# Kernel optimization log

Measured on AMD Instinct MI355X. Metric: run time of the kernel, lower is better.

Reference implementation:

```python
"""Hybrid decoder trunk: DEPTH post-norm (DeepNorm) layers with adaLN conditioning.

Each layer applies two conditioned sub-layers:
  1. a parallel-branch token mixer (Griffin/Hawk-style gated merge) with
     A) causal sliding-window grouped-query attention (window 128) with learned
        per-head attention sinks, ALiBi distance penalty, in banded blocks;
     B) causal dilated sliding-window attention (LongNet mixture of dilations),
        head groups (128,1),(512,4),(2048,16), keys gathered by stride, group
        outputs mixed by their softmax denominators;
     both branches read one combined input projection, are lifted to D_MODEL,
     merged by per-channel sigmoid gates and passed through one output projection;
  2. a dense SwiGLU FFN.
  x <- LayerNorm(alpha * x + gate_c * sublayer(x * (1 + scale_c) + shift_c)).

Inputs: x (BATCH, SEQ, D_MODEL), c (BATCH, D_MODEL), per-layer parameters stacked
over a leading DEPTH axis. Output: (BATCH, SEQ, D_MODEL).
"""
import jax, jax.numpy as jnp
from jax import lax
import numpy as np

D_MODEL = 1024
BATCH = 2
SEQ = 16384
DEPTH = 4

HEAD_DIM = 64
A_Q_HEADS = 8
A_KV_HEADS = 2
A_WINDOW = 128
B_GROUPS = ((128, 1), (512, 4), (2048, 16))
B_HEADS_PER_GROUP = 4
B_HEADS = B_HEADS_PER_GROUP * len(B_GROUPS)
N_ATTN_HEADS = A_Q_HEADS + B_HEADS
BLOCK = 128
A_Q_W = A_Q_HEADS * HEAD_DIM
A_KV_W = A_KV_HEADS * HEAD_DIM
B_W = B_HEADS * HEAD_DIM
B_OUT_W = B_HEADS_PER_GROUP * HEAD_DIM
IN_SPLITS = (A_Q_W, A_KV_W, A_KV_W, B_W, B_W, B_W, D_MODEL, D_MODEL)
IN_W = sum(IN_SPLITS)
D_FF = ((8 * D_MODEL + 3 * 256 - 1) // (3 * 256)) * 256
DN_ALPHA = (2 * DEPTH) ** 0.25
DN_BETA = (8 * DEPTH) ** -0.25
LN_EPS = 1e-5
NEG_INF = -1e30


def layer_norm(x, g, b):
    xf = x.astype(jnp.float32)
    mu = xf.mean(-1, keepdims=True)
    var = jnp.square(xf - mu).mean(-1, keepdims=True)
    y = (xf - mu) * lax.rsqrt(var + LN_EPS)
    return (y * g.astype(jnp.float32) + b.astype(jnp.float32)).astype(x.dtype)


def alibi_slopes(n):
    return jnp.exp2(-8.0 * jnp.arange(1, n + 1, dtype=jnp.float32) / n)


def banded_attention(q, k, v, slopes, max_dist, stride, sinks=None):
    """Causal banded attention: query t sees keys s with 0 <= t-s <= max_dist.
    q: (b, L, H, dh); k, v: (b, L, Hkv, dh); slopes: (H,); ALiBi penalty uses the
    real token distance (t-s)*stride. Optional per-head sink logits (H,) join the
    softmax denominator. Returns o (b, L, H, dh) and log-denominator lse (b, L, H)."""
    bt, L, H, dh = q.shape
    hkv = k.shape[2]
    G = H // hkv
    nb = -(-L // BLOCK)
    Lp = nb * BLOCK
    q = jnp.pad(q, ((0, 0), (0, Lp - L), (0, 0), (0, 0)))
    kv_pad = ((0, 0), (BLOCK, Lp - L), (0, 0), (0, 0))
    k = jnp.pad(k, kv_pad).reshape(bt, nb + 1, BLOCK, hkv, dh)
    v = jnp.pad(v, kv_pad).reshape(bt, nb + 1, BLOCK, hkv, dh)
    kw = jnp.concatenate([k[:, :-1], k[:, 1:]], axis=2)
    vw = jnp.concatenate([v[:, :-1], v[:, 1:]], axis=2)
    qb = q.reshape(bt, nb, BLOCK, hkv, G, dh)
    s = jnp.einsum('bnqhgd,bnshd->bnhgqs', qb, kw,
                   preferred_element_type=jnp.float32) * (dh ** -0.5)
    qi = jnp.arange(BLOCK)[:, None]
    sj = jnp.arange(2 * BLOCK)[None, :]
    dist = qi + BLOCK - sj
    kpos = jnp.arange(nb)[:, None] * BLOCK + jnp.arange(2 * BLOCK)[None, :] - BLOCK
    valid = ((dist >= 0) & (dist <= max_dist))[None] & (kpos >= 0)[:, None, :]
    bias = -(slopes.astype(jnp.float32).reshape(hkv, G, 1, 1)
             * (dist * stride).astype(jnp.float32))
    s = jnp.where(valid[None, :, None, None], s + bias, NEG_INF)
    m = s.max(-1)
    if sinks is not None:
        sink = sinks.astype(jnp.float32).reshape(1, 1, hkv, G, 1)
        m = jnp.maximum(m, sink)
    e = jnp.exp(s - m[..., None])
    den = e.sum(-1)
    if sinks is not None:
        den = den + jnp.exp(sink - m)
    lse = m + jnp.log(den)
    p = (e / den[..., None]).astype(v.dtype)
    o = jnp.einsum('bnhgqs,bnshd->bnqhgd', p, vw).reshape(bt, Lp, H, dh)[:, :L]
    lse = lse.transpose(0, 1, 4, 2, 3).reshape(bt, Lp, H)[:, :L]
    return o, lse


def dilated_group(q, k, v, slopes, window, dilation):
    """Query t attends to t, t-d, t-2d, ... down to t-window (keys gathered by
    stride d): fold the sequence into d residue classes, then band of window/d."""
    b, S, h, dh = q.shape
    n = S // dilation

    def fold(t):
        return t.reshape(b, n, dilation, h, dh).transpose(0, 2, 1, 3, 4).reshape(b * dilation, n, h, dh)

    o, lse = banded_attention(fold(q), fold(k), fold(v), slopes, window // dilation, dilation)
    o = o.reshape(b, dilation, n, h, dh).transpose(0, 2, 1, 3, 4).reshape(b, S, h, dh)
    lse = lse.reshape(b, dilation, n, h).transpose(0, 2, 1, 3).reshape(b, S, h)
    return o, lse


def token_mixer(u, w_in, sinks, w_a, w_b, w_o):
    b, S, _ = u.shape
    idx = list(np.cumsum(IN_SPLITS)[:-1])
    qa, ka, va, qb, kb, vb, ga, gb = jnp.split(u @ w_in, idx, axis=-1)
    slopes = alibi_slopes(N_ATTN_HEADS)
    ya, _ = banded_attention(qa.reshape(b, S, A_Q_HEADS, HEAD_DIM),
                             ka.reshape(b, S, A_KV_HEADS, HEAD_DIM),
                             va.reshape(b, S, A_KV_HEADS, HEAD_DIM),
                             slopes[:A_Q_HEADS], A_WINDOW - 1, 1, sinks)
    ya = ya.reshape(b, S, A_Q_W)
    gshape = (b, S, len(B_GROUPS), B_HEADS_PER_GROUP, HEAD_DIM)
    qb, kb, vb = qb.reshape(gshape), kb.reshape(gshape), vb.reshape(gshape)
    outs, lses = [], []
    for g, (window, dilation) in enumerate(B_GROUPS):
        lo = A_Q_HEADS + g * B_HEADS_PER_GROUP
        o, l = dilated_group(qb[:, :, g], kb[:, :, g], vb[:, :, g],
                             slopes[lo:lo + B_HEADS_PER_GROUP], window, dilation)
        outs.append(o)
        lses.append(l)
    wts = jax.nn.softmax(jnp.stack(lses), axis=0)
    yb = (jnp.stack(outs) * wts[..., None].astype(u.dtype)).sum(0).reshape(b, S, B_OUT_W)
    merged = jax.nn.sigmoid(ga) * (ya @ w_a) + jax.nn.sigmoid(gb) * (yb @ w_b)
    return merged @ w_o


def swiglu(u, w_gate, w_up, w_down):
    return (jax.nn.silu(u @ w_gate) * (u @ w_up)) @ w_down


def setup_inputs(seed: int = 0) -> dict:
    key = jax.random.key(seed)
    ks = jax.random.split(key, 20)
    nrm = lambda k, shape, s: jax.random.normal(k, shape, jnp.float32) * s
    L, D = DEPTH, D_MODEL
    return {
        "x": nrm(ks[0], (BATCH, SEQ, D), 1.0),
        "c": nrm(ks[1], (BATCH, D), 1.0),
        "w_ada": nrm(ks[2], (L, D, 6 * D), 0.5 * D ** -0.5),
        "b_ada": nrm(ks[3], (L, 6 * D), 0.02),
        "w_in": nrm(ks[4], (L, D, IN_W), D ** -0.5),
        "sinks": nrm(ks[5], (L, A_Q_HEADS), 0.5),
        "w_a": nrm(ks[6], (L, A_Q_W, D), A_Q_W ** -0.5),
        "w_b": nrm(ks[7], (L, B_OUT_W, D), B_OUT_W ** -0.5),
        "w_o": nrm(ks[8], (L, D, D), DN_BETA * D ** -0.5),
        "ln1_g": 1.0 + nrm(ks[9], (L, D), 0.02),
        "ln1_b": nrm(ks[10], (L, D), 0.02),
        "w_gate": nrm(ks[11], (L, D, D_FF), D ** -0.5),
        "w_up": nrm(ks[12], (L, D, D_FF), D ** -0.5),
        "w_down": nrm(ks[13], (L, D_FF, D), DN_BETA * D_FF ** -0.5),
        "ln2_g": 1.0 + nrm(ks[14], (L, D), 0.02),
        "ln2_b": nrm(ks[15], (L, D), 0.02),
    }


def reference(x, c, w_ada, b_ada, w_in, sinks, w_a, w_b, w_o, ln1_g, ln1_b,
              w_gate, w_up, w_down, ln2_g, ln2_b):
    sc = jax.nn.silu(c)
    for l in range(DEPTH):
        mod = (sc @ w_ada[l] + b_ada[l])[:, None, :]
        sh1, s1, g1, sh2, s2, g2 = jnp.split(mod, 6, axis=-1)
        u = x * (1 + s1) + sh1
        x = layer_norm(DN_ALPHA * x + g1 * token_mixer(u, w_in[l], sinks[l], w_a[l], w_b[l], w_o[l]),
                       ln1_g[l], ln1_b[l])
        u = x * (1 + s2) + sh2
        x = layer_norm(DN_ALPHA * x + g2 * swiglu(u, w_gate[l], w_up[l], w_down[l]),
                       ln2_g[l], ln2_b[l])
    return x
```

## Files before the change

kernel.hip:

```cpp
#include <hip/hip_runtime.h>
#include <hip/hip_cooperative_groups.h>
#include <cstdio>
#include <cstdint>
namespace cg = cooperative_groups;

constexpr int BATCH = 2, SEQ = 16384, DM = 1024, DEPTH = 4, NTOK = BATCH * SEQ;
constexpr int INW = 5120, DFF = 2816, NGU = 2 * DFF;
constexpr int QA_OFF = 0, KA_OFF = 512, VA_OFF = 640, QB_OFF = 768, KB_OFF = 1536, VB_OFF = 2304, GA_OFF = 3072, GB_OFF = 4096;
constexpr float LN_EPS = 1e-5f;
constexpr float DN_ALPHA = 1.681792830507429f;
constexpr float LOG2E = 1.4426950408889634f;
constexpr float QSCALE = 0.125f * LOG2E;

namespace pg8 {
#define PG8_LAS __attribute__((address_space(3)))
typedef unsigned short bf16_t;
typedef short bf16x8 __attribute__((ext_vector_type(8)));
typedef float f32x4 __attribute__((ext_vector_type(4)));
typedef unsigned u32x4 __attribute__((ext_vector_type(4)));
constexpr int BM = 256, BK = 64, HALF = 128, HTB = HALF * BK * 2  , STAGE_BYTES = 8 * HTB, NXCD = 8, WGM = 8;

__host__ __device__ __forceinline__ int lds_byte(int r, int c) { const int st = (r >> 4) * 2 + (c >> 5), rr = r & 15, cc = c & 31, ob = rr * 64 + cc * 2; return st * 1024 + (ob ^ (((ob >> 9) & 1) << 5)); }
__host__ __device__ __forceinline__ void stage_rc(int b, int& R, int& C) { const int st = b / 1024, sb = b % 1024, swz = sb ^ (((sb >> 9) & 1) << 5); R = (st >> 1) * 16 + swz / 64; C = (st & 1) * 32 + (swz % 64) / 2; }
__host__ __device__ __forceinline__ int perm32(int rho) { const int n = rho >> 4, i = rho & 15; return 8 * (i >> 2) + 4 * n + (i & 3); }

struct Unit { int pm, pn; };
struct Gemm { const bf16_t* A; const bf16_t* Bt; int M, N, K; };

struct StaticOrder {
    int nM, nN, nwg, G, c;
    __host__ __device__ void init(int M, int N, int G_, int c_) { nM = M / BM; nN = N / BM; nwg = nM * nN; G = G_; c = c_; }
    __host__ __device__ bool next(int i, Unit& u) const {
        const long L = (long)i * G + c; if (L >= nwg) return false;
        int wgid = (int)L; { const int q = nwg / NXCD, r = nwg % NXCD, xcd = wgid % NXCD, off = wgid / NXCD; wgid = (xcd < r ? xcd * (q + 1) : r * (q + 1) + (xcd - r) * q) + off; }
        const int nig = WGM * nN, gid = wgid / nig, fm = gid * WGM, gsz = (nM - fm) < WGM ? (nM - fm) : WGM;
        u.pm = fm + ((wgid % nig) % gsz); u.pn = (wgid % nig) / gsz; return true;
    }
    __device__ __forceinline__ void a_ready(const Unit&) const {}
    __device__ __forceinline__ void done(const Unit&) const {}
};

__device__ __forceinline__ unsigned cvt_pk_bf16(float lo, float hi) { unsigned r; asm volatile("v_cvt_pk_bf16_f32 %0, %1, %2" : "=v"(r) : "v"(lo), "v"(hi)); return r; }
__device__ __forceinline__ float bf_lo(unsigned w) { return __uint_as_float(w << 16); }
__device__ __forceinline__ float bf_hi(unsigned w) { return __uint_as_float(w & 0xffff0000u); }
__device__ __forceinline__ float fast_sigmoid(float v) { return __builtin_amdgcn_rcpf(1.0f + __builtin_amdgcn_exp2f(-v * 1.4426950408889634f)); }

struct EpiIn {
    static constexpr bool PERM = true, AFTER_DRAIN = false;
    bf16_t* O; float qscale;
    __device__ __forceinline__ void operator()(const f32x4 (&acc)[2][2][4][2], const Unit& u, int wr, int wc, int fr, int fq) const {
        const int row0 = u.pm * BM + wr * 64 + fr, col0 = u.pn * BM + wc * 32 + 8 * fq;
        const int mode = (u.pn <= 1 || (u.pn >= 3 && u.pn <= 5)) ? 1 : (u.pn >= 12 ? 2 : 0);
#pragma unroll
        for (int ai = 0; ai < 2; ++ai)
#pragma unroll
            for (int m = 0; m < 4; ++m) { bf16_t* rowp = O + (size_t)(row0 + ai * HALF + m * 16) * 5120 + col0;
#pragma unroll
                for (int bj = 0; bj < 2; ++bj) { f32x4 v0 = acc[ai][bj][m][0], v1 = acc[ai][bj][m][1];
                    if (mode == 1) { v0 = v0 * qscale; v1 = v1 * qscale; }
                    else if (mode == 2) {
#pragma unroll
                        for (int e = 0; e < 4; ++e) { v0[e] = fast_sigmoid(v0[e]); v1[e] = fast_sigmoid(v1[e]); } }
                    u32x4 w; w.x = cvt_pk_bf16(v0[0], v0[1]); w.y = cvt_pk_bf16(v0[2], v0[3]); w.z = cvt_pk_bf16(v1[0], v1[1]); w.w = cvt_pk_bf16(v1[2], v1[3]);
                    *(u32x4*)(rowp + bj * HALF) = w; } }
    }
};
template <bool ACCUM> struct EpiGate {
    static constexpr bool PERM = true, AFTER_DRAIN = false;
    bf16_t* O; const bf16_t* G; int goff;
    __device__ __forceinline__ void operator()(const f32x4 (&acc)[2][2][4][2], const Unit& u, int wr, int wc, int fr, int fq) const {
        const int row0 = u.pm * BM + wr * 64 + fr, col0 = u.pn * BM + wc * 32 + 8 * fq;
#pragma unroll
        for (int ai = 0; ai < 2; ++ai)
#pragma unroll
            for (int m = 0; m < 4; ++m) { const size_t row = (size_t)(row0 + ai * HALF + m * 16); bf16_t* rowp = O + row * 1024 + col0; const bf16_t* gp = G + row * 5120 + goff + col0;
#pragma unroll
                for (int bj = 0; bj < 2; ++bj) { const f32x4 v0 = acc[ai][bj][m][0], v1 = acc[ai][bj][m][1];
                    const u32x4 g = *(const u32x4*)(gp + bj * HALF);
                    float o[8];
                    o[0] = bf_lo(g.x) * v0[0]; o[1] = bf_hi(g.x) * v0[1]; o[2] = bf_lo(g.y) * v0[2]; o[3] = bf_hi(g.y) * v0[3];
                    o[4] = bf_lo(g.z) * v1[0]; o[5] = bf_hi(g.z) * v1[1]; o[6] = bf_lo(g.w) * v1[2]; o[7] = bf_hi(g.w) * v1[3];
                    if (ACCUM) { const u32x4 p = *(const u32x4*)(rowp + bj * HALF);
                        o[0] += bf_lo(p.x); o[1] += bf_hi(p.x); o[2] += bf_lo(p.y); o[3] += bf_hi(p.y); o[4] += bf_lo(p.z); o[5] += bf_hi(p.z); o[6] += bf_lo(p.w); o[7] += bf_hi(p.w); }
                    u32x4 w; w.x = cvt_pk_bf16(o[0], o[1]); w.y = cvt_pk_bf16(o[2], o[3]); w.z = cvt_pk_bf16(o[4], o[5]); w.w = cvt_pk_bf16(o[6], o[7]);
                    *(u32x4*)(rowp + bj * HALF) = w; }
                asm volatile("" ::: "memory"); }
    }
};
struct EpiRes {
    static constexpr bool PERM = false, AFTER_DRAIN = false;
    const float* xres; float* z; const float* gmod0; const float* gmod1; float alpha;
    __device__ __forceinline__ void operator()(const f32x4 (&acc)[2][2][4][2], const Unit& u, int wr, int wc, int fr, int fq) const {
        const int row0 = u.pm * BM + wr * 64 + fr, col0 = u.pn * BM + wc * 32 + 4 * fq;
        const float* gm = (u.pm < 64) ? gmod0 : gmod1;
        f32x4 gv[2][2];
#pragma unroll
        for (int bj = 0; bj < 2; ++bj)
#pragma unroll
            for (int n = 0; n < 2; ++n) gv[bj][n] = *(const f32x4*)(gm + col0 + bj * HALF + n * 16);
#pragma unroll
        for (int ai = 0; ai < 2; ++ai)
#pragma unroll
            for (int m = 0; m < 4; ++m) { const size_t off = (size_t)(row0 + ai * HALF + m * 16) * 1024 + col0;
#pragma unroll
                for (int bj = 0; bj < 2; ++bj)
#pragma unroll
                    for (int n = 0; n < 2; ++n) { const f32x4 xv = *(const f32x4*)(xres + off + bj * HALF + n * 16);
                        *(f32x4*)(z + off + bj * HALF + n * 16) = xv * alpha + gv[bj][n] * acc[ai][bj][m][n]; } }
    }
};
struct EpiSwiGLU {
    static constexpr bool PERM = true, AFTER_DRAIN = false;
    bf16_t* O;
    __device__ __forceinline__ void operator()(const f32x4 (&acc)[2][2][4][2], const Unit& u, int wr, int wc, int fr, int fq) const {
        const int row0 = u.pm * BM + wr * 64 + fr, col0 = u.pn * HALF + wc * 32 + 8 * fq;
#pragma unroll
        for (int ai = 0; ai < 2; ++ai)
#pragma unroll
            for (int m = 0; m < 4; ++m) { bf16_t* rowp = O + (size_t)(row0 + ai * HALF + m * 16) * 2816 + col0;
                float o[8];
#pragma unroll
                for (int n = 0; n < 2; ++n)
#pragma unroll
                    for (int e = 0; e < 4; ++e) { const float g = acc[ai][0][m][n][e], up = acc[ai][1][m][n][e]; o[4 * n + e] = g * fast_sigmoid(g) * up; }
                u32x4 w; w.x = cvt_pk_bf16(o[0], o[1]); w.y = cvt_pk_bf16(o[2], o[3]); w.z = cvt_pk_bf16(o[4], o[5]); w.w = cvt_pk_bf16(o[6], o[7]);
                *(u32x4*)(rowp) = w; }
    }
};

template <class Epi, class Sched, bool ALIGN_EPI = false, bool SP2 = false>
__device__ __forceinline__ void gemm_phase(PG8_LAS unsigned char* lds, const Gemm g, const Sched& S, const Epi& E) {
    int tid_ = threadIdx.x; asm volatile("" : "+v"(tid_)); const int tid = tid_, wid = __builtin_amdgcn_readfirstlane(tid >> 6), lane = tid & 63, wr = wid >> 2, wc = wid & 3, fr = lane & 15, fq = lane >> 4;
    const int K = g.K, nt = K / BK;
    unsigned voffA[2], voffB[2];
#pragma unroll
    for (int i = 0; i < 2; ++i) { int R, C; stage_rc(tid * 16 + i * 8192, R, C); const int Rb = Epi::PERM ? ((R & ~31) + perm32(R & 31)) : R;
        voffA[i] = (unsigned)(R * K + C) * 2u; voffB[i] = (unsigned)(Rb * K + C) * 2u; }
    const size_t kstep = (size_t)(BK * 2);
    const size_t hstep = (size_t)HALF * K * 2;
    const size_t tstep = 2 * hstep;
    const unsigned ldsw = (unsigned)wid * 1024u;
    const int aoff = lds_byte(wr * 64 + fr, fq * 8), boff = lds_byte(wc * 32 + fr, fq * 8);
#define PG8_SA(b, h) (((b) * 2 + (h)) * HTB)
#define PG8_SB(b, h) ((4 + (b) * 2 + (h)) * HTB)
#define PG8_STAGE(bufoff, gbase, voff) do { _Pragma("unroll") for (int _i = 0; _i < 2; ++_i) \
        __builtin_amdgcn_global_load_lds((const unsigned*)((const char*)(gbase) + (voff)[_i]), (PG8_LAS unsigned*)(lds + (bufoff) + ldsw + _i * 8192), 16, 0, 0); } while (0)
#define PG8_LDA(dst, b, h) do { _Pragma("unroll") for (int m = 0; m < 4; ++m) _Pragma("unroll") for (int k = 0; k < 2; ++k) dst[m][k] = *(const PG8_LAS bf16x8*)(lds + PG8_SA(b, h) + aoff + m * 2048 + k * 1024); } while (0)
#define PG8_LDB(dst, b, h) do { _Pragma("unroll") for (int n = 0; n < 2; ++n) _Pragma("unroll") for (int k = 0; k < 2; ++k) dst[n][k] = *(const PG8_LAS bf16x8*)(lds + PG8_SB(b, h) + boff + n * 2048 + k * 1024); } while (0)
#define PG8_MMA(ai, bj, At, Bt) do { __builtin_amdgcn_s_setprio(1); _Pragma("unroll") for (int m = 0; m < 4; ++m) _Pragma("unroll") for (int n = 0; n < 2; ++n) _Pragma("unroll") for (int k = 0; k < 2; ++k) \
        acc[ai][bj][m][n] = __builtin_amdgcn_mfma_f32_16x16x32_bf16(Bt[n][k], At[m][k], acc[ai][bj][m][n], 0, 0, 0); __builtin_amdgcn_s_setprio(0); } while (0)
#define PG8_WAIT_V(n) asm volatile("s_waitcnt vmcnt(" #n ")" ::: "memory")
#define PG8_WAIT_L(n) asm volatile("s_waitcnt lgkmcnt(" #n ")" ::: "memory")
#define PG8_BAR __builtin_amdgcn_s_barrier()
#define PG8_SCHED __builtin_amdgcn_sched_barrier(0)
    Unit cur, nxt; int ui = 0;
    if (!S.next(0, cur)) return;
    f32x4 acc[2][2][4][2];
#pragma unroll
    for (int a = 0; a < 2; ++a)
#pragma unroll
        for (int b = 0; b < 2; ++b)
#pragma unroll
            for (int m = 0; m < 4; ++m)
#pragma unroll
                for (int n = 0; n < 2; ++n) acc[a][b][m][n] = (f32x4){0.f, 0.f, 0.f, 0.f};
    bf16x8 At[4][2], B0[2][2], B1[2][2];
    const char* cA = (const char*)g.A + (size_t)cur.pm * tstep; const char* cB = (const char*)g.Bt + (size_t)cur.pn * tstep;
    S.a_ready(cur);
    if constexpr (SP2) {
        PG8_STAGE(PG8_SB(0, 0), cB, voffB); PG8_STAGE(PG8_SB(0, 1), cB + hstep, voffB); PG8_STAGE(PG8_SA(0, 0), cA, voffA); PG8_STAGE(PG8_SA(0, 1), cA + hstep, voffA);
        if (wr == 1) PG8_BAR;
        PG8_WAIT_V(2); PG8_BAR;
        PG8_STAGE(PG8_SB(1, 0), cB + kstep, voffB); PG8_STAGE(PG8_SA(1, 0), cA + kstep, voffA); PG8_STAGE(PG8_SB(1, 1), cB + hstep + kstep, voffB);
        PG8_WAIT_V(6); PG8_BAR;
    } else {
        PG8_STAGE(PG8_SB(0, 0), cB, voffB); PG8_STAGE(PG8_SA(0, 0), cA, voffA); PG8_STAGE(PG8_SB(0, 1), cB + hstep, voffB); PG8_STAGE(PG8_SA(0, 1), cA + hstep, voffA);
        if (wr == 1) PG8_BAR;
        PG8_WAIT_V(4); PG8_BAR;
        PG8_STAGE(PG8_SB(1, 0), cB + kstep, voffB); PG8_STAGE(PG8_SA(1, 0), cA + kstep, voffA); PG8_STAGE(PG8_SB(1, 1), cB + hstep + kstep, voffB);
        PG8_WAIT_V(6); PG8_BAR;
    }
    for (;;) {
        const bool has_next = S.next(ui + 1, nxt);
        const char* nA = has_next ? (const char*)g.A + (size_t)nxt.pm * tstep : cA; const char* nB = has_next ? (const char*)g.Bt + (size_t)nxt.pn * tstep : cB;
        for (int t = 0; t < nt; t += 2) {
            const bool last = (t == nt - 2);
            const char* a1 = cA + (size_t)(t + 1) * kstep;
            const char* a2 = last ? nA : cA + (size_t)(t + 2) * kstep; const char* b2 = last ? nB : cB + (size_t)(t + 2) * kstep;
            const char* a3 = a2 + kstep; const char* b3 = b2 + kstep;
            if (last && has_next) S.a_ready(nxt);
            if constexpr (SP2) {
            PG8_LDB(B0, 0, 0); PG8_LDB(B1, 0, 1); PG8_SCHED; PG8_LDA(At, 0, 0); PG8_STAGE(PG8_SA(1, 1), a1 + hstep, voffA);
            PG8_WAIT_V(8); PG8_WAIT_L(0); PG8_BAR; PG8_MMA(0, 0, At, B0); PG8_MMA(0, 1, At, B1); PG8_BAR; PG8_SCHED;
            PG8_LDA(At, 0, 1); PG8_STAGE(PG8_SB(0, 0), b2, voffB); PG8_STAGE(PG8_SB(0, 1), b2 + hstep, voffB); PG8_STAGE(PG8_SA(0, 0), a2, voffA);
            PG8_WAIT_V(8); PG8_WAIT_L(0); PG8_BAR; PG8_MMA(1, 0, At, B0); PG8_MMA(1, 1, At, B1); PG8_BAR; PG8_SCHED;
            PG8_LDB(B0, 1, 0); PG8_LDB(B1, 1, 1); PG8_SCHED; PG8_LDA(At, 1, 0); PG8_STAGE(PG8_SA(0, 1), a2 + hstep, voffA);
            PG8_WAIT_V(8); PG8_WAIT_L(0); PG8_BAR; PG8_MMA(0, 0, At, B0); PG8_MMA(0, 1, At, B1); PG8_BAR; PG8_SCHED;
            PG8_LDA(At, 1, 1); PG8_STAGE(PG8_SB(1, 0), b3, voffB); PG8_STAGE(PG8_SB(1, 1), b3 + hstep, voffB); PG8_STAGE(PG8_SA(1, 0), a3, voffA);
            PG8_WAIT_V(8); PG8_WAIT_L(0); PG8_BAR; PG8_MMA(1, 0, At, B0); PG8_MMA(1, 1, At, B1); PG8_BAR; PG8_SCHED;
            } else {
            PG8_LDB(B0, 0, 0); PG8_SCHED; PG8_LDA(At, 0, 0); PG8_STAGE(PG8_SA(1, 1), a1 + hstep, voffA);
            PG8_WAIT_L(8); PG8_BAR; PG8_WAIT_L(0); PG8_MMA(0, 0, At, B0); PG8_BAR; PG8_SCHED;
            PG8_LDB(B1, 0, 1); PG8_STAGE(PG8_SB(0, 0), b2, voffB);
            PG8_BAR; PG8_WAIT_L(0); PG8_MMA(0, 1, At, B1); PG8_BAR;
            PG8_LDA(At, 0, 1); PG8_STAGE(PG8_SA(0, 0), a2, voffA);
            PG8_BAR; PG8_WAIT_L(0); PG8_MMA(1, 0, At, B0); PG8_BAR; PG8_SCHED;
            PG8_STAGE(PG8_SB(0, 1), b2 + hstep, voffB);
            PG8_WAIT_V(6); PG8_BAR; PG8_MMA(1, 1, At, B1); PG8_BAR;
            PG8_LDB(B0, 1, 0); PG8_SCHED; PG8_LDA(At, 1, 0); PG8_STAGE(PG8_SA(0, 1), a2 + hstep, voffA);
            PG8_WAIT_L(8); PG8_BAR; PG8_WAIT_L(0); PG8_MMA(0, 0, At, B0); PG8_BAR; PG8_SCHED;
            PG8_LDB(B1, 1, 1); PG8_STAGE(PG8_SB(1, 0), b3, voffB);
            PG8_BAR; PG8_WAIT_L(0); PG8_MMA(0, 1, At, B1); PG8_BAR;
            PG8_LDA(At, 1, 1); PG8_STAGE(PG8_SA(1, 0), a3, voffA);
            PG8_BAR; PG8_WAIT_L(0); PG8_MMA(1, 0, At, B0); PG8_BAR; PG8_SCHED;
            PG8_STAGE(PG8_SB(1, 1), b3 + hstep, voffB);
            PG8_WAIT_V(6); PG8_BAR; PG8_MMA(1, 1, At, B1); PG8_BAR;
            }
        }
        if constexpr (ALIGN_EPI) { if (wr == 0) PG8_BAR; }
        if constexpr (!Epi::AFTER_DRAIN) { E(acc, cur, wr, wc, fr, fq); S.done(cur); }
        if (!has_next) break;
#pragma unroll
        for (int a = 0; a < 2; ++a)
#pragma unroll
            for (int b = 0; b < 2; ++b)
#pragma unroll
                for (int m = 0; m < 4; ++m)
#pragma unroll
                    for (int n = 0; n < 2; ++n) acc[a][b][m][n] = (f32x4){0.f, 0.f, 0.f, 0.f};
        cur = nxt; cA = nA; cB = nB; ++ui;
        if constexpr (ALIGN_EPI) { if (wr == 1) PG8_BAR; }
    }
    PG8_WAIT_V(0);
    if constexpr (!ALIGN_EPI) { if (wr == 0) PG8_BAR; }
    PG8_BAR;
    if constexpr (Epi::AFTER_DRAIN) { E.fused(acc, cur, wr, wc, fr, fq, lds, wid, lane); S.done(cur); }
#undef PG8_SA
#undef PG8_SB
#undef PG8_STAGE
#undef PG8_LDA
#undef PG8_LDB
#undef PG8_MMA
#undef PG8_WAIT_V
#undef PG8_WAIT_L
#undef PG8_BAR
#undef PG8_SCHED
}
}

#define LAS __attribute__((address_space(3)))
typedef unsigned short bf16;
typedef unsigned v4u __attribute__((ext_vector_type(4)));
typedef unsigned v2u __attribute__((ext_vector_type(2)));
typedef float f32x4 __attribute__((ext_vector_type(4)));
typedef float f32x16 __attribute__((ext_vector_type(16)));
typedef short bf16x8 __attribute__((ext_vector_type(8)));
typedef short v4i16_t __attribute__((ext_vector_type(4)));
using pg8::cvt_pk_bf16; using pg8::bf_lo; using pg8::bf_hi;

#define XB_TMO      128
#define XB_XCNT(j)  (256  + 64 * (j))
#define XB_XSUB(j)  (1280 + 64 * (j))
#define XB_XGEN(j)  (2304 + 64 * (j))
#define XB_TOP      3328
#define XB_TOPGEN   3392
#define XCD_BAR_WORDS 3456
#define XB_SPIN_CAP (1u << 18)

__device__ __forceinline__ unsigned xb_ld(unsigned* p)              { return __hip_atomic_load(p, __ATOMIC_RELAXED, __HIP_MEMORY_SCOPE_AGENT); }
__device__ __forceinline__ unsigned xb_add(unsigned* p, unsigned v) { return __hip_atomic_fetch_add(p, v, __ATOMIC_RELAXED, __HIP_MEMORY_SCOPE_AGENT); }
__device__ __forceinline__ unsigned xb_xcc_id() { return (unsigned)__builtin_amdgcn_s_getreg((3 << 11) | 20) & 0xFu; }
#define XB_SPIN(cond, bar) do { unsigned _sp = 0; while (cond) { __builtin_amdgcn_s_sleep(1); \
    if ((++_sp & 255u) == 0u) { if (xb_ld(&(bar)[XB_TMO])) break; if (_sp > XB_SPIN_CAP) { atomicAdd(&(bar)[XB_TMO], 1u); break; } } } } while (0)

struct XcdBarrier {
    unsigned* bar; unsigned x;
    volatile LAS unsigned* st;
};

__device__ __forceinline__ XcdBarrier xcd_barrier_post(unsigned* bar, volatile LAS unsigned* st) {
    XcdBarrier b; b.bar = bar; b.x = xb_xcc_id(); b.st = st;
    if (threadIdx.x == 0) (void)xb_add(&bar[XB_XCNT(b.x)], 1u);
    return b;
}
__device__ __forceinline__ void xcd_barrier_complete(unsigned* bar, unsigned x, unsigned& nloc, unsigned& nx) {
    const unsigned G = gridDim.x * gridDim.y * gridDim.z;
    unsigned sum, cnt, mine, sp = 0u;
    for (;;) {
        sum = 0u; cnt = 0u; mine = 0u;
#pragma unroll
        for (unsigned j = 0; j < 16; ++j) { const unsigned c = xb_ld(&bar[XB_XCNT(j)]); sum += c; cnt += (c > 0u) ? 1u : 0u; mine = (j == x) ? c : mine; }
        if (sum == G) break;
        __builtin_amdgcn_s_sleep(1);
        if ((++sp & 255u) == 0u) { if (xb_ld(&bar[XB_TMO])) break; if (sp > XB_SPIN_CAP) { atomicAdd(&bar[XB_TMO], 1u); break; } }
    }
    nloc = mine > 0u ? mine : 1u; nx = cnt > 0u ? cnt : 1u;
}

__device__ __forceinline__ void xcd_barrier(const XcdBarrier& b) {
    asm volatile("s_waitcnt vmcnt(0)" ::: "memory");
    __syncthreads();
    if (threadIdx.x == 0) {
        unsigned* bar = b.bar;
        __builtin_amdgcn_s_waitcnt(0);
        unsigned nloc = b.st[0], nx = b.st[1];
        if (nloc == 0u) { xcd_barrier_complete(bar, b.x, nloc, nx); b.st[0] = nloc; b.st[1] = nx; }
        const unsigned old = xb_add(&bar[XB_XSUB(b.x)], 1u);
        const unsigned gen = old / nloc;
        if (old + 1u == (gen + 1u) * nloc) {
            __builtin_amdgcn_fence(__ATOMIC_RELEASE, "agent");
            asm volatile("s_waitcnt vmcnt(0)" ::: "memory");
            const unsigned og = xb_add(&bar[XB_TOP], 1u);
            const unsigned tg = og / nx;
            if (og + 1u == (tg + 1u) * nx) xb_add(&bar[XB_TOPGEN], 1u);
            else XB_SPIN(xb_ld(&bar[XB_TOPGEN]) == tg, bar);
            __builtin_amdgcn_fence(__ATOMIC_ACQUIRE, "agent");
            xb_add(&bar[XB_XGEN(b.x)], 1u);
            asm volatile("s_waitcnt vmcnt(0)" ::: "memory");
        } else {
            XB_SPIN(xb_ld(&bar[XB_XGEN(b.x)]) == gen, bar);
            __builtin_amdgcn_fence(__ATOMIC_ACQUIRE, "agent");
            asm volatile("s_waitcnt vmcnt(0)" ::: "memory");
        }
    }
    __syncthreads();
}


constexpr int NWAVES = 8, NTHREADS = 512;
constexpr int LDS_BYTES = 147456;
constexpr int MISC_OFF = 131072 + 320;
constexpr size_t MiB = 1u << 20;
constexpr size_t WS_MOD = 0;
constexpr size_t WS_BAR = 512 * 1024;
constexpr size_t WS_LSE = 1 * MiB;
constexpr size_t WS_W = 3 * MiB;
constexpr size_t W_IN = 0, W_A = 10 * MiB, W_B = 11 * MiB, W_O = 12 * MiB, W_GU = 14 * MiB, W_D = 25 * MiB;
constexpr size_t WS_U = 34 * MiB;
constexpr size_t WS_YA = 98 * MiB;
constexpr size_t WS_YB = 130 * MiB;
constexpr size_t WS_QKVG = 146 * MiB;
constexpr size_t WS_END = 466 * MiB;

struct Params {
    const float *x, *c, *w_ada, *b_ada, *w_in, *sinks, *w_a, *w_b, *w_o, *ln1_g, *ln1_b, *w_gate, *w_up, *w_down, *ln2_g, *ln2_b;
    float* out; unsigned char* ws;
};

__device__ __forceinline__ int opaque_tid() { int t = threadIdx.x; asm volatile("" : "+v"(t)); return t; }
__device__ __forceinline__ float wave_sum(float v) {
#pragma unroll
    for (int o = 1; o < 64; o <<= 1) v += __shfl_xor(v, o);
    return v;
}

__device__ __forceinline__ void phase_mods(const Params& P, unsigned char* lds) {
    float* red = (float*)lds;
    float* mod = (float*)(P.ws + WS_MOD);
    const int tid = opaque_tid(), kg = tid >> 4, cl = tid & 15;
    for (int item = blockIdx.x; item < DEPTH * 96; item += gridDim.x) {
        const int l = item / 96, j0 = (item % 96) * 64;
        const float* w = P.w_ada + (size_t)l * DM * 6 * DM + j0 + 4 * cl;
        f32x4 a0 = {0.f, 0.f, 0.f, 0.f}, a1 = {0.f, 0.f, 0.f, 0.f};
#pragma unroll 8
        for (int kk = 0; kk < 32; ++kk) { const int k = kg * 32 + kk;
            const f32x4 wv = *(const f32x4*)(w + (size_t)k * 6 * DM);
            const float c0 = P.c[k], c1 = P.c[DM + k];
            const float s0 = c0 / (1.f + __expf(-c0)), s1 = c1 / (1.f + __expf(-c1));
            a0 += wv * s0; a1 += wv * s1; }
        float* rp = red + (kg * 16 + cl) * 8;
        rp[0] = a0[0]; rp[1] = a0[1]; rp[2] = a0[2]; rp[3] = a0[3]; rp[4] = a1[0]; rp[5] = a1[1]; rp[6] = a1[2]; rp[7] = a1[3];
        __syncthreads();
        if (tid < 128) { const int c2 = tid >> 3, i = tid & 7; float s = 0.f;
#pragma unroll 8
            for (int g = 0; g < 32; ++g) s += red[(g * 16 + c2) * 8 + i];
            const int b = i >> 2, col = j0 + 4 * c2 + (i & 3);
            mod[(size_t)(l * 2 + b) * 6 * DM + col] = s + P.b_ada[(size_t)l * 6 * DM + col]; }
        __syncthreads();
    }
}

__device__ __forceinline__ unsigned f2bf(float f) { unsigned u = __builtin_bit_cast(unsigned, f); return (u + 0x7fffu + ((u >> 16) & 1u)) >> 16; }
__device__ __forceinline__ unsigned pk2(float lo, float hi) { return f2bf(lo) | (f2bf(hi) << 16); }
__device__ __forceinline__ void transpose_item(const float* W, int K, int N, bf16* WT, int mode, float* scr, int item, int lane) {
    const int nblk = N / 32, kb = item / nblk, nb = item % nblk, k0 = 64 * kb, n0 = 32 * nb;
    const int drow0 = (mode == 0) ? n0 : ((n0 >> 7) * 256 + (n0 & 127) + (mode == 2 ? 128 : 0));
#pragma unroll 8
    for (int i = 0; i < 32; ++i) { const int kk = 2 * i + (lane >> 5); scr[kk * 33 + (lane & 31)] = W[(size_t)(k0 + kk) * N + n0 + (lane & 31)]; }
    asm volatile("s_waitcnt lgkmcnt(0)" ::: "memory");
    const int c = lane & 7;
#pragma unroll
    for (int j = 0; j < 4; ++j) { const int n = (lane >> 3) + 8 * j; const float* s = scr + (8 * c) * 33 + n;
        v4u o; o.x = pk2(s[0 * 33], s[1 * 33]); o.y = pk2(s[2 * 33], s[3 * 33]); o.z = pk2(s[4 * 33], s[5 * 33]); o.w = pk2(s[6 * 33], s[7 * 33]);
        *(v4u*)(WT + (size_t)(drow0 + n) * K + k0 + 8 * c) = o; }
    asm volatile("s_waitcnt lgkmcnt(0)" ::: "memory");
}
__device__ __forceinline__ void phase_weights(const Params& P, int l, unsigned char* lds) {
    const int tid = opaque_tid(), lane = tid & 63, wave = tid >> 6;
    float* scr = (float*)(lds + wave * 16384);
    bf16* Wb = (bf16*)(P.ws + WS_W);
    constexpr int I_IN = 16 * 160, I_A = 8 * 32, I_B = 4 * 32, I_O = 16 * 32, I_G = 16 * 88, I_D = 44 * 32;
    constexpr int NITEMS = I_IN + I_A + I_B + I_O + 2 * I_G + I_D;
    const int gw = blockIdx.x * NWAVES + wave, NGW = gridDim.x * NWAVES;
    for (int it = gw; it < NITEMS; it += NGW) {
        int r = it;
        if (r < I_IN) { transpose_item(P.w_in + (size_t)l * DM * INW, DM, INW, Wb + W_IN / 2, 0, scr, r, lane); continue; } r -= I_IN;
        if (r < I_A) { transpose_item(P.w_a + (size_t)l * 512 * DM, 512, DM, Wb + W_A / 2, 0, scr, r, lane); continue; } r -= I_A;
        if (r < I_B) { transpose_item(P.w_b + (size_t)l * 256 * DM, 256, DM, Wb + W_B / 2, 0, scr, r, lane); continue; } r -= I_B;
        if (r < I_O) { transpose_item(P.w_o + (size_t)l * DM * DM, DM, DM, Wb + W_O / 2, 0, scr, r, lane); continue; } r -= I_O;
        if (r < I_G) { transpose_item(P.w_gate + (size_t)l * DM * DFF, DM, DFF, Wb + W_GU / 2, 1, scr, r, lane); continue; } r -= I_G;
        if (r < I_G) { transpose_item(P.w_up + (size_t)l * DM * DFF, DM, DFF, Wb + W_GU / 2, 2, scr, r, lane); continue; } r -= I_G;
        transpose_item(P.w_down + (size_t)l * DFF * DM, DFF, DM, Wb + W_D / 2, 0, scr, r, lane);
    }
}

template <bool DO_LN, bool WRITE_X, bool WRITE_U>
__device__ __forceinline__ void phase_rows(const float* src, float* xdst, bf16* udst, const float* gamma, const float* beta, const float* modl, int sc_off, int sh_off) {
    const int tid = opaque_tid(), lane = tid & 63, wave = tid >> 6;
    const int gw = blockIdx.x * NWAVES + wave, NGW = gridDim.x * NWAVES;
    for (int m = gw; m < NTOK; m += NGW) {
        const f32x4* xr = (const f32x4*)(src + (size_t)m * DM) + lane;
        f32x4 v[4];
#pragma unroll
        for (int j = 0; j < 4; ++j) v[j] = xr[64 * j];
        if (DO_LN) {
            float s = 0.f;
#pragma unroll
            for (int j = 0; j < 4; ++j) s += (v[j].x + v[j].y) + (v[j].z + v[j].w);
            const float mean = wave_sum(s) * (1.f / DM); float s2 = 0.f;
#pragma unroll
            for (int j = 0; j < 4; ++j) { v[j] = v[j] - mean; s2 += (v[j].x * v[j].x + v[j].y * v[j].y) + (v[j].z * v[j].z + v[j].w * v[j].w); }
            const float rstd = 1.f / sqrtf(wave_sum(s2) * (1.f / DM) + LN_EPS);
#pragma unroll
            for (int j = 0; j < 4; ++j) { const f32x4 g = ((const f32x4*)gamma)[lane + 64 * j], b = ((const f32x4*)beta)[lane + 64 * j]; v[j] = v[j] * rstd * g + b; }
        }
        if (WRITE_X) { f32x4* xo = (f32x4*)(xdst + (size_t)m * DM) + lane;
#pragma unroll
            for (int j = 0; j < 4; ++j) xo[64 * j] = v[j]; }
        if (WRITE_U) { const float* mb = modl + (m >= SEQ ? 6 * DM : 0); v2u* uo = (v2u*)(udst + (size_t)m * DM) + lane;
#pragma unroll
            for (int j = 0; j < 4; ++j) { const f32x4 sc = ((const f32x4*)(mb + sc_off))[lane + 64 * j], sh = ((const f32x4*)(mb + sh_off))[lane + 64 * j];
                const f32x4 uu = v[j] * (sc + 1.0f) + sh; v2u w; w.x = cvt_pk_bf16(uu.x, uu.y); w.y = cvt_pk_bf16(uu.z, uu.w); uo[64 * j] = w; } }
    }
}

constexpr int KV_STRIDE = 144;
constexpr int KV_ROWS = 384;
constexpr int LDS_K = 0, LDS_V = KV_ROWS * KV_STRIDE;
__device__ __forceinline__ v4i16_t tr_read(const LAS unsigned char* p) { return __builtin_amdgcn_ds_read_tr16_b64_v4i16((LAS v4i16_t*)p); }

__device__ __forceinline__ void phase_attention(const Params& P, int layer, LAS unsigned char* lds) {
    const int tid = opaque_tid(), lane = tid & 63, wave = __builtin_amdgcn_readfirstlane(tid >> 6), r32 = lane & 31, hi = lane >> 5;
    const bf16* QKVG = (const bf16*)(P.ws + WS_QKVG);
    bf16* OG = (bf16*)(P.ws + WS_U);
    bf16* YA = (bf16*)(P.ws + WS_YA);
    float* LSE = (float*)(P.ws + WS_LSE);
    for (int u = blockIdx.x; u < 2560; u += gridDim.x) {
        int b, d, r, n0, nrows, kcol, vcol, qcol, q0, sidx, maxdist, opitch, ocol; bf16* obase; float m_init, l_init; int lse_idx = -1;
        if (u < 1536) {
            const int blk = u & 63, t = u >> 6; b = t / 12; const int g = (t % 12) >> 2, j = t & 3;
            d = 1 << (2 * g); const int nblk = 64 >> (2 * g); r = blk / nblk; n0 = (blk % nblk) * 256; nrows = 384;
            kcol = KB_OFF + g * 256 + j * 64; vcol = VB_OFF + g * 256 + j * 64; qcol = QB_OFF + g * 256 + j * 64; q0 = n0 + 32 * wave;
            sidx = 8 + 4 * g + j; maxdist = 128; obase = OG; opitch = 768; ocol = g * 256 + j * 64; m_init = -1e30f; l_init = 0.f; lse_idx = g * 4 + j;
        } else {
            const int ua = u - 1536, blk = ua & 255, t = ua >> 8; b = t >> 1; const int kvh = t & 1; d = 1; r = 0; n0 = blk * 64; nrows = 192;
            kcol = KA_OFF + kvh * 64; vcol = VA_OFF + kvh * 64; const int head = kvh * 4 + (wave >> 1); qcol = QA_OFF + head * 64; q0 = n0 + 32 * (wave & 1);
            sidx = head; maxdist = 127; obase = YA; opitch = 512; ocol = head * 64; m_init = P.sinks[layer * 8 + head] * LOG2E; l_init = (hi == 0) ? 1.f : 0.f;
        }
        const float slope2 = exp2f(-8.0f * (float)(sidx + 1) / 20.0f) * (float)d * LOG2E;
        bf16x8 qf[4];
        { const size_t qtok = (size_t)b * SEQ + r + (size_t)d * (q0 + r32); const bf16* qp = QKVG + qtok * INW + qcol + 8 * hi;
#pragma unroll
          for (int d0 = 0; d0 < 4; ++d0) qf[d0] = *(const bf16x8*)(qp + 16 * d0); }
        { v4u kr[6], vr[6];
#pragma unroll
          for (int it = 0; it < 6; ++it) { const int c = tid + it * NTHREADS; const int R = c >> 3, ch = c & 7; const int kn = n0 - 128 + R;
              kr[it] = (v4u){0u, 0u, 0u, 0u}; vr[it] = (v4u){0u, 0u, 0u, 0u};
              if (R < nrows && kn >= 0) { const bf16* src = QKVG + ((size_t)b * SEQ + r + (size_t)d * kn) * INW + 8 * ch; kr[it] = *(const v4u*)(src + kcol); vr[it] = *(const v4u*)(src + vcol); } }
#pragma unroll
          for (int it = 0; it < 6; ++it) { const int c = tid + it * NTHREADS; const int R = c >> 3, ch = c & 7;
              if (R < nrows) { *(LAS v4u*)(lds + LDS_K + R * KV_STRIDE + 16 * ch) = kr[it]; *(LAS v4u*)(lds + LDS_V + R * KV_STRIDE + 16 * ch) = vr[it]; } } }
        __syncthreads();
        float m = m_init, l = l_init; f32x16 o0, o1;
#pragma unroll
        for (int i = 0; i < 16; ++i) { o0[i] = 0.f; o1[i] = 0.f; }
        const int rowb = q0 - n0;
        const int kappa = (r32 & ~12) | ((r32 & 4) << 1) | ((r32 & 8) >> 1);
        const LAS unsigned char* kbase = lds + LDS_K + (rowb + kappa) * KV_STRIDE + 16 * hi;
        const LAS unsigned char* vbase = lds + LDS_V + (rowb + 8 * hi + ((lane & 15) >> 2)) * KV_STRIDE + (16 * ((lane >> 4) & 1) + 4 * (lane & 3)) * 2;
#pragma unroll 1
        for (int jt = 0; jt < 5; ++jt) {
            f32x16 S;
#pragma unroll
            for (int i = 0; i < 16; ++i) S[i] = 0.f;
#pragma unroll
            for (int d0 = 0; d0 < 4; ++d0) { const bf16x8 kf = *(const LAS bf16x8*)(kbase + jt * 32 * KV_STRIDE + 32 * d0); S = __builtin_amdgcn_mfma_f32_32x32x16_bf16(kf, qf[d0], S, 0, 0, 0); }
            const int dist0 = r32 + 128 - 32 * jt - 8 * hi, kn0 = q0 - 128 + 32 * jt + 8 * hi;
            float mx = -INFINITY;
#pragma unroll
            for (int i = 0; i < 16; ++i) { const int off = (i & 7) + 16 * (i >> 3); const int dist = dist0 - off, key = kn0 + off;
                const bool valid = (dist >= 0) && (dist <= maxdist) && (key >= 0);
                S[i] = valid ? (S[i] - slope2 * (float)dist) : -INFINITY; mx = fmaxf(mx, S[i]); }
            mx = fmaxf(mx, __shfl_xor(mx, 32));
            const float mn = fmaxf(m, mx), alpha = __builtin_amdgcn_exp2f(m - mn); m = mn;
            float ls = 0.f;
#pragma unroll
            for (int i = 0; i < 16; ++i) { S[i] = __builtin_amdgcn_exp2f(S[i] - mn); ls += S[i]; }
            l = l * alpha + ls;
#pragma unroll
            for (int i = 0; i < 16; ++i) { o0[i] *= alpha; o1[i] *= alpha; }
            bf16x8 pf[2];
#pragma unroll
            for (int s = 0; s < 2; ++s) { v4u w; w.x = cvt_pk_bf16(S[8 * s + 0], S[8 * s + 1]); w.y = cvt_pk_bf16(S[8 * s + 2], S[8 * s + 3]); w.z = cvt_pk_bf16(S[8 * s + 4], S[8 * s + 5]); w.w = cvt_pk_bf16(S[8 * s + 6], S[8 * s + 7]);
                pf[s] = __builtin_bit_cast(bf16x8, w); }
#pragma unroll
            for (int s = 0; s < 2; ++s) {
                const LAS unsigned char* vp = vbase + (jt * 32 + 16 * s) * KV_STRIDE;
                const v4i16_t a0 = tr_read(vp), a1 = tr_read(vp + 4 * KV_STRIDE), b0 = tr_read(vp + 64), b1 = tr_read(vp + 4 * KV_STRIDE + 64);
                const bf16x8 vf0 = (bf16x8){a0[0], a0[1], a0[2], a0[3], a1[0], a1[1], a1[2], a1[3]};
                const bf16x8 vf1 = (bf16x8){b0[0], b0[1], b0[2], b0[3], b1[0], b1[1], b1[2], b1[3]};
                o0 = __builtin_amdgcn_mfma_f32_32x32x16_bf16(vf0, pf[s], o0, 0, 0, 0);
                o1 = __builtin_amdgcn_mfma_f32_32x32x16_bf16(vf1, pf[s], o1, 0, 0, 0);
            }
        }
        l += __shfl_xor(l, 32);
        const float inv = 1.0f / l;
        { const size_t otok = (size_t)b * SEQ + r + (size_t)d * (q0 + r32); bf16* op = obase + otok * opitch + ocol + 4 * hi;
#pragma unroll
          for (int g4 = 0; g4 < 4; ++g4) {
              v2u w0, w1; w0.x = cvt_pk_bf16(o0[4 * g4] * inv, o0[4 * g4 + 1] * inv); w0.y = cvt_pk_bf16(o0[4 * g4 + 2] * inv, o0[4 * g4 + 3] * inv);
              w1.x = cvt_pk_bf16(o1[4 * g4] * inv, o1[4 * g4 + 1] * inv); w1.y = cvt_pk_bf16(o1[4 * g4 + 2] * inv, o1[4 * g4 + 3] * inv);
              *(v2u*)(op + 8 * g4) = w0; *(v2u*)(op + 32 + 8 * g4) = w1; }
          if (lse_idx >= 0 && hi == 0) LSE[otok * 12 + lse_idx] = m + __builtin_amdgcn_logf(l); }
        __syncthreads();
    }
}

__device__ __forceinline__ void phase_combine(const Params& P) {
    const bf16* OG = (const bf16*)(P.ws + WS_U); bf16* YB = (bf16*)(P.ws + WS_YB); const float* LSE = (const float*)(P.ws + WS_LSE);
    const int nth = gridDim.x * NTHREADS;
    for (int idx = blockIdx.x * NTHREADS + opaque_tid(); idx < NTOK * 32; idx += nth) {
        const int tok = idx >> 5, ch = idx & 31, j = ch >> 3;
        const float l0 = LSE[(size_t)tok * 12 + j], l1 = LSE[(size_t)tok * 12 + 4 + j], l2 = LSE[(size_t)tok * 12 + 8 + j];
        const float M = fmaxf(l0, fmaxf(l1, l2));
        float w0 = __builtin_amdgcn_exp2f(l0 - M), w1 = __builtin_amdgcn_exp2f(l1 - M), w2 = __builtin_amdgcn_exp2f(l2 - M);
        const float inv = 1.0f / (w0 + w1 + w2); w0 *= inv; w1 *= inv; w2 *= inv;
        const bf16* op = OG + (size_t)tok * 768 + ch * 8;
        const v4u a = *(const v4u*)op, b = *(const v4u*)(op + 256), c = *(const v4u*)(op + 512);
        v4u o;
        o.x = cvt_pk_bf16(w0 * bf_lo(a.x) + w1 * bf_lo(b.x) + w2 * bf_lo(c.x), w0 * bf_hi(a.x) + w1 * bf_hi(b.x) + w2 * bf_hi(c.x));
        o.y = cvt_pk_bf16(w0 * bf_lo(a.y) + w1 * bf_lo(b.y) + w2 * bf_lo(c.y), w0 * bf_hi(a.y) + w1 * bf_hi(b.y) + w2 * bf_hi(c.y));
        o.z = cvt_pk_bf16(w0 * bf_lo(a.z) + w1 * bf_lo(b.z) + w2 * bf_lo(c.z), w0 * bf_hi(a.z) + w1 * bf_hi(b.z) + w2 * bf_hi(c.z));
        o.w = cvt_pk_bf16(w0 * bf_lo(a.w) + w1 * bf_lo(b.w) + w2 * bf_lo(c.w), w0 * bf_hi(a.w) + w1 * bf_hi(b.w) + w2 * bf_hi(c.w));
        *(v4u*)(YB + (size_t)tok * 256 + ch * 8) = o;
    }
}

template <int l> __device__ __forceinline__ void layer_body(const Params& P, const XcdBarrier& bar, unsigned char* lds, LAS unsigned char* L, int G, int bid, float* mod, bf16* Wb, bf16* U, bf16* YA, bf16* YB, bf16* QKVG) {
        const float* modl = mod + (size_t)l * 2 * 6 * DM;
        { pg8::Gemm g{U, Wb + W_IN / 2, NTOK, INW, DM}; pg8::StaticOrder S; S.init(NTOK, INW, G, bid);
          pg8::EpiIn E{QKVG, QSCALE};
          pg8::gemm_phase<pg8::EpiIn, pg8::StaticOrder, true, true>(L, g, S, E); }
        xcd_barrier(bar);
        phase_attention(P, l, L);
        xcd_barrier(bar);
        phase_combine(P);
        xcd_barrier(bar);
        { pg8::Gemm g{YA, Wb + W_A / 2, NTOK, DM, 512}; pg8::StaticOrder S; S.init(NTOK, DM, G, bid);
          pg8::EpiGate<false> E{U, QKVG, GA_OFF};
          pg8::gemm_phase<pg8::EpiGate<false>, pg8::StaticOrder, true, true>(L, g, S, E); }
        { pg8::Gemm g{YB, Wb + W_B / 2, NTOK, DM, 256}; pg8::StaticOrder S; S.init(NTOK, DM, G, bid);
          pg8::EpiGate<true> E{U, QKVG, GB_OFF};
          pg8::gemm_phase<pg8::EpiGate<true>, pg8::StaticOrder, true, true>(L, g, S, E); }
        xcd_barrier(bar);
        { pg8::Gemm g{U, Wb + W_O / 2, NTOK, DM, DM}; pg8::StaticOrder S; S.init(NTOK, DM, G, bid);
          pg8::EpiRes E{l == 0 ? P.x : P.out, P.out, modl + 2 * DM, modl + 6 * DM + 2 * DM, DN_ALPHA};
          pg8::gemm_phase<pg8::EpiRes, pg8::StaticOrder, true, true>(L, g, S, E); }
        xcd_barrier(bar);
        phase_rows<true, true, true>(P.out, P.out, U, P.ln1_g + l * DM, P.ln1_b + l * DM, modl, 4 * DM, 3 * DM);
        xcd_barrier(bar);
        { pg8::Gemm g{U, Wb + W_GU / 2, NTOK, NGU, DM}; pg8::StaticOrder S; S.init(NTOK, NGU, G, bid);
          pg8::EpiSwiGLU E{QKVG};
          pg8::gemm_phase<pg8::EpiSwiGLU, pg8::StaticOrder, true, true>(L, g, S, E); }
        xcd_barrier(bar);
        { pg8::Gemm g{QKVG, Wb + W_D / 2, NTOK, DM, DFF}; pg8::StaticOrder S; S.init(NTOK, DM, G, bid);
          pg8::EpiRes E{P.out, P.out, modl + 5 * DM, modl + 6 * DM + 5 * DM, DN_ALPHA};
          pg8::gemm_phase<pg8::EpiRes, pg8::StaticOrder, true, true>(L, g, S, E); }
        xcd_barrier(bar);
        if (l + 1 < DEPTH) {
            phase_rows<true, true, true>(P.out, P.out, U, P.ln2_g + l * DM, P.ln2_b + l * DM, modl + 2 * 6 * DM, 1 * DM, 0 * DM);
            phase_weights(P, l + 1, lds);
            xcd_barrier(bar);
        } else {
            phase_rows<true, true, false>(P.out, P.out, nullptr, P.ln2_g + l * DM, P.ln2_b + l * DM, nullptr, 0, 0);
        }
}

__global__ void __launch_bounds__(NTHREADS, 2) fwd_megakernel(Params P) {
    extern __shared__ __attribute__((aligned(16))) unsigned char lds[];
    cg::grid_group grid = cg::this_grid();
    LAS unsigned char* L = (LAS unsigned char*)lds;
    const int G = gridDim.x, bid = blockIdx.x;
    unsigned char* ws = P.ws;
    float* mod = (float*)(ws + WS_MOD);
    bf16* Wb = (bf16*)(ws + WS_W);
    bf16* U = (bf16*)(ws + WS_U); bf16* YA = (bf16*)(ws + WS_YA); bf16* YB = (bf16*)(ws + WS_YB); bf16* QKVG = (bf16*)(ws + WS_QKVG);

    unsigned* barw = (unsigned*)(ws + WS_BAR);
    if (bid == 0) for (int i = threadIdx.x; i < XCD_BAR_WORDS; i += NTHREADS) __hip_atomic_store(barw + i, 0u, __ATOMIC_RELAXED, __HIP_MEMORY_SCOPE_AGENT);
    volatile LAS unsigned* MISC = (volatile LAS unsigned*)(L + MISC_OFF);
    if (threadIdx.x < 32) MISC[threadIdx.x] = 0u;
    __syncthreads();
    phase_mods(P, lds);
    phase_weights(P, 0, lds);
    grid.sync();
    const XcdBarrier bar = xcd_barrier_post(barw, MISC + 8);
    phase_rows<false, false, true>(P.x, nullptr, U, nullptr, nullptr, mod, 1 * DM, 0 * DM);
    xcd_barrier(bar);

    layer_body<0>(P, bar, lds, L, G, bid, mod, Wb, U, YA, YB, QKVG);
    layer_body<1>(P, bar, lds, L, G, bid, mod, Wb, U, YA, YB, QKVG);
    layer_body<2>(P, bar, lds, L, G, bid, mod, Wb, U, YA, YB, QKVG);
    layer_body<3>(P, bar, lds, L, G, bid, mod, Wb, U, YA, YB, QKVG);
}

extern "C" void kernel_launch(void* const* d_in, const int* in_sizes, int n_in, void* d_out, int out_size, void* d_ws, size_t ws_size, hipStream_t stream) {
    static int grid = 0;
    if (grid == 0) {
        if (n_in != 16 || in_sizes[0] != NTOK * DM || out_size != NTOK * DM || ws_size < WS_END) { fprintf(stderr, "kernel_launch: unexpected shapes (n_in %d, in0 %d, out %d, ws %zu)\n", n_in, n_in > 0 ? in_sizes[0] : -1, out_size, ws_size); grid = -1; return; }
        int dev = 0, cus = 0, per_cu = 0;
        hipGetDevice(&dev); hipDeviceGetAttribute(&cus, hipDeviceAttributeMultiprocessorCount, dev);
        hipFuncSetAttribute((const void*)fwd_megakernel, hipFuncAttributeMaxDynamicSharedMemorySize, LDS_BYTES);
        hipOccupancyMaxActiveBlocksPerMultiprocessor(&per_cu, (const void*)fwd_megakernel, NTHREADS, LDS_BYTES);
        (void)hipGetLastError();
        if (per_cu < 1) { fprintf(stderr, "kernel_launch: occupancy query says %d blocks per CU\n", per_cu); per_cu = 1; }
        grid = cus;
    }
    if (grid < 0) return;
    Params p{};
    p.x = (const float*)d_in[0]; p.c = (const float*)d_in[1]; p.w_ada = (const float*)d_in[2]; p.b_ada = (const float*)d_in[3]; p.w_in = (const float*)d_in[4]; p.sinks = (const float*)d_in[5];
    p.w_a = (const float*)d_in[6]; p.w_b = (const float*)d_in[7]; p.w_o = (const float*)d_in[8]; p.ln1_g = (const float*)d_in[9]; p.ln1_b = (const float*)d_in[10];
    p.w_gate = (const float*)d_in[11]; p.w_up = (const float*)d_in[12]; p.w_down = (const float*)d_in[13]; p.ln2_g = (const float*)d_in[14]; p.ln2_b = (const float*)d_in[15];
    p.out = (float*)d_out; p.ws = (unsigned char*)d_ws;
    void* args[] = {&p};
    hipError_t e = hipLaunchCooperativeKernel((const void*)fwd_megakernel, dim3(grid), dim3(NTHREADS), args, LDS_BYTES, stream);
    if (e != hipSuccess) fprintf(stderr, "kernel_launch: cooperative launch failed: %s (grid %d)\n", hipGetErrorString(e), grid);
}
```

Measured before the change: 5.432 ms.

## Fold LayerNorm and adaLN modulation into GEMM epilogues with row-stat partials

The standalone LayerNorm/modulation row passes are replaced by folding them into the GEMMs. Each residual epilogue writes the pre-norm sum in fp16 plus per-row partial sums and sums of squares. The next GEMM applies rstd and the mean correction, using precomputed column-sum and bias vectors staged in LDS, before its activation epilogue. The change also adds an fp16 MFMA path, a split-weight (Bt1/mb) mechanism, batched gate loads in the gate epilogue, and compact QKV/gate buffer layouts. It removes full-tensor read/write passes and grid barriers, at the cost of numerical differences (one-pass variance, fp16 storage of the residual) and more epilogue work and register pressure.

```diff
diff --git a/kernel.hip b/kernel.hip
--- a/kernel.hip
+++ b/kernel.hip
@@ -17,6 +17,15 @@
 typedef unsigned short bf16_t;
 typedef short bf16x8 __attribute__((ext_vector_type(8)));
 typedef float f32x4 __attribute__((ext_vector_type(4)));
+typedef _Float16 f16x8 __attribute__((ext_vector_type(8)));
+typedef _Float16 f16x2 __attribute__((ext_vector_type(2)));
+template <bool F16> __device__ __forceinline__ f32x4 mma16(bf16x8 a, bf16x8 b, f32x4 c) {
+    if constexpr (F16) return __builtin_amdgcn_mfma_f32_16x16x32_f16(__builtin_bit_cast(f16x8, a), __builtin_bit_cast(f16x8, b), c, 0, 0, 0);
+    else return __builtin_amdgcn_mfma_f32_16x16x32_bf16(a, b, c, 0, 0, 0);
+}
+__device__ __forceinline__ unsigned pk_f16(float lo, float hi) { const f16x2 v = {(_Float16)lo, (_Float16)hi}; return __builtin_bit_cast(unsigned, v); }
+__device__ __forceinline__ float h_lo(unsigned w) { return (float)__builtin_bit_cast(f16x2, w).x; }
+__device__ __forceinline__ float h_hi(unsigned w) { return (float)__builtin_bit_cast(f16x2, w).y; }
 typedef unsigned u32x4 __attribute__((ext_vector_type(4)));
 constexpr int BM = 256, BK = 64, HALF = 128, HTB = HALF * BK * 2  , STAGE_BYTES = 8 * HTB, NXCD = 8, WGM = 8;
 
@@ -25,7 +34,7 @@
 __host__ __device__ __forceinline__ int perm32(int rho) { const int n = rho >> 4, i = rho & 15; return 8 * (i >> 2) + 4 * n + (i & 3); }
 
 struct Unit { int pm, pn; };
-struct Gemm { const bf16_t* A; const bf16_t* Bt; int M, N, K; };
+struct Gemm { const bf16_t* A; const bf16_t* Bt; int M, N, K; const bf16_t* Bt1; int mb; };
 
 struct StaticOrder {
     int nM, nN, nwg, G, c;
@@ -44,19 +53,63 @@
 __device__ __forceinline__ float bf_lo(unsigned w) { return __uint_as_float(w << 16); }
 __device__ __forceinline__ float bf_hi(unsigned w) { return __uint_as_float(w & 0xffff0000u); }
 __device__ __forceinline__ float fast_sigmoid(float v) { return __builtin_amdgcn_rcpf(1.0f + __builtin_amdgcn_exp2f(-v * 1.4426950408889634f)); }
-
-struct EpiIn {
+typedef unsigned u32x2 __attribute__((ext_vector_type(2)));
+typedef float f32x2 __attribute__((ext_vector_type(2)));
+
+__device__ __forceinline__ void row_stats(const float* stat, size_t row, int fq, float& rstd, float& nmr) {
+    const f32x4* p = (const f32x4*)(stat + row * 32 + 8 * fq);
+    const f32x4 a = p[0], b = p[1];
+    float s = (a[0] + a[2]) + (b[0] + b[2]), q = (a[1] + a[3]) + (b[1] + b[3]);
+    s += __shfl_xor(s, 16); q += __shfl_xor(q, 16); s += __shfl_xor(s, 32); q += __shfl_xor(q, 32);
+    const float mean = s * (1.0f / 1024.0f), var = q * (1.0f / 1024.0f) - mean * mean;
+    rstd = __builtin_amdgcn_rsqf(var + 1e-5f); nmr = -rstd * mean;
+}
+
+constexpr int EPI_TAB = 131072 + 1024, EPI_VEC = EPI_TAB + 8192;
+struct PanelSlots { int pm0, pm1, pm2, pm3; __device__ __forceinline__ int slot(int pm) const { return pm == pm0 ? 0 : (pm == pm1 ? 1 : (pm == pm2 ? 2 : 3)); } };
+__device__ __forceinline__ PG8_LAS unsigned char* epi_lds(int off) { return (PG8_LAS unsigned char*)(unsigned)off; }
+__device__ __forceinline__ void dma_vec(const float* src, PG8_LAS unsigned char* dst) { __builtin_amdgcn_global_load_lds((const unsigned*)src, (PG8_LAS unsigned*)dst, 4, 0, 0); }
+template <bool LN> struct EpiIn {
     static constexpr bool PERM = true, AFTER_DRAIN = false;
-    bf16_t* O; float qscale;
-    __device__ __forceinline__ void operator()(const f32x4 (&acc)[2][2][4][2], const Unit& u, int wr, int wc, int fr, int fq) const {
-        const int row0 = u.pm * BM + wr * 64 + fr, col0 = u.pn * BM + wc * 32 + 8 * fq;
+    bf16_t* QKV; bf16_t* GATES; float qscale; int pm0, pm1, pm2, pm3; const float* cs; const float* bi;
+    __device__ __forceinline__ void prefetch(const Unit& u, int wid, int wc, int lane) const {
+        const int vo = (u.pm >= 64 ? 5120 : 0) + u.pn * BM + wc * 32 + (lane >> 5) * HALF + (lane & 31);
+        dma_vec(cs + vo, epi_lds(EPI_VEC) + wid * 512); dma_vec(bi + vo, epi_lds(EPI_VEC) + wid * 512 + 256);
+    }
+    __device__ __forceinline__ void init(f32x4 (&acc)[2][2][4][2], const Unit&, int, int, int, int) const {
+#pragma unroll
+        for (int a = 0; a < 2; ++a)
+#pragma unroll
+            for (int b = 0; b < 2; ++b)
+#pragma unroll
+                for (int m = 0; m < 4; ++m)
+#pragma unroll
+                    for (int n = 0; n < 2; ++n) acc[a][b][m][n] = (f32x4){0.f, 0.f, 0.f, 0.f};
+    }
+    __device__ __forceinline__ void operator()(const f32x4 (&acc)[2][2][4][2], const Unit& u, int wr, int wc, int fr_, int fq_) const {
+        int fr = fr_, fq = fq_; asm volatile("" : "+v"(fr), "+v"(fq));
+        const int row0 = u.pm * BM + wr * 64 + fr, cl0 = wc * 32 + 8 * fq;
         const int mode = (u.pn <= 1 || (u.pn >= 3 && u.pn <= 5)) ? 1 : (u.pn >= 12 ? 2 : 0);
+        bf16_t* obase; int pitch;
+        if (u.pn < 12) { obase = QKV + u.pn * BM + cl0; pitch = 3072; } else { obase = GATES + (u.pn - 12) * BM + cl0; pitch = 2048; }
+        f32x4 csv[2][2], biv[2][2]; float rsa[2][4], nma[2][4];
+        { const PG8_LAS unsigned char* vb = epi_lds(EPI_VEC) + (wr * 4 + wc) * 512 + 32 * fq;
+#pragma unroll
+          for (int bj = 0; bj < 2; ++bj)
+#pragma unroll
+              for (int n = 0; n < 2; ++n) { csv[bj][n] = *(const PG8_LAS f32x4*)(vb + bj * 128 + 16 * n); biv[bj][n] = *(const PG8_LAS f32x4*)(vb + 256 + bj * 128 + 16 * n); }
+          const PG8_LAS unsigned char* tb = epi_lds(EPI_TAB) + ((u.pm == pm0 ? 0 : (u.pm == pm1 ? 1 : (u.pm == pm2 ? 2 : 3))) * 256 + wr * 64 + fr) * 8;
+#pragma unroll
+          for (int ai = 0; ai < 2; ++ai)
+#pragma unroll
+              for (int m = 0; m < 4; ++m) { rsa[ai][m] = 1.f; nma[ai][m] = 0.f; if (LN) { const f32x2 t = *(const PG8_LAS f32x2*)(tb + (ai * HALF + m * 16) * 8); rsa[ai][m] = t.x; nma[ai][m] = t.y; } } }
 #pragma unroll
         for (int ai = 0; ai < 2; ++ai)
 #pragma unroll
-            for (int m = 0; m < 4; ++m) { bf16_t* rowp = O + (size_t)(row0 + ai * HALF + m * 16) * 5120 + col0;
-#pragma unroll
-                for (int bj = 0; bj < 2; ++bj) { f32x4 v0 = acc[ai][bj][m][0], v1 = acc[ai][bj][m][1];
+            for (int m = 0; m < 4; ++m) { const size_t row = (size_t)(row0 + ai * HALF + m * 16); bf16_t* rowp = obase + row * pitch;
+                const float rstd = rsa[ai][m], nmr = nma[ai][m];
+#pragma unroll
+                for (int bj = 0; bj < 2; ++bj) { f32x4 v0 = acc[ai][bj][m][0] * rstd + (csv[bj][0] * nmr + biv[bj][0]), v1 = acc[ai][bj][m][1] * rstd + (csv[bj][1] * nmr + biv[bj][1]);
                     if (mode == 1) { v0 = v0 * qscale; v1 = v1 * qscale; }
                     else if (mode == 2) {
 #pragma unroll
@@ -68,67 +121,133 @@
 template <bool ACCUM> struct EpiGate {
     static constexpr bool PERM = true, AFTER_DRAIN = false;
     bf16_t* O; const bf16_t* G; int goff;
-    __device__ __forceinline__ void operator()(const f32x4 (&acc)[2][2][4][2], const Unit& u, int wr, int wc, int fr, int fq) const {
+    __device__ __forceinline__ void prefetch(const Unit&, int, int, int) const {}
+    __device__ __forceinline__ void init(f32x4 (&acc)[2][2][4][2], const Unit&, int, int, int, int) const {
+#pragma unroll
+        for (int a = 0; a < 2; ++a)
+#pragma unroll
+            for (int b = 0; b < 2; ++b)
+#pragma unroll
+                for (int m = 0; m < 4; ++m)
+#pragma unroll
+                    for (int n = 0; n < 2; ++n) acc[a][b][m][n] = (f32x4){0.f, 0.f, 0.f, 0.f};
+    }
+    __device__ __forceinline__ void operator()(const f32x4 (&acc)[2][2][4][2], const Unit& u, int wr, int wc, int fr_, int fq_) const {
+        int fr = fr_, fq = fq_; asm volatile("" : "+v"(fr), "+v"(fq));
         const int row0 = u.pm * BM + wr * 64 + fr, col0 = u.pn * BM + wc * 32 + 8 * fq;
 #pragma unroll
-        for (int ai = 0; ai < 2; ++ai)
-#pragma unroll
-            for (int m = 0; m < 4; ++m) { const size_t row = (size_t)(row0 + ai * HALF + m * 16); bf16_t* rowp = O + row * 1024 + col0; const bf16_t* gp = G + row * 5120 + goff + col0;
+        for (int ai = 0; ai < 2; ++ai) {
+            u32x4 gq[4][2], pq[4][2];
+#pragma unroll
+            for (int m = 0; m < 4; ++m)
+#pragma unroll
+                for (int bj = 0; bj < 2; ++bj) { const size_t row = (size_t)(row0 + ai * HALF + m * 16);
+                    gq[m][bj] = *(const u32x4*)(G + row * 2048 + goff + col0 + bj * HALF);
+                    if (ACCUM) pq[m][bj] = *(const u32x4*)(O + row * 1024 + col0 + bj * HALF); }
+#pragma unroll
+            for (int m = 0; m < 4; ++m) { const size_t row = (size_t)(row0 + ai * HALF + m * 16); bf16_t* rowp = O + row * 1024 + col0;
 #pragma unroll
                 for (int bj = 0; bj < 2; ++bj) { const f32x4 v0 = acc[ai][bj][m][0], v1 = acc[ai][bj][m][1];
-                    const u32x4 g = *(const u32x4*)(gp + bj * HALF);
+                    const u32x4 g = gq[m][bj];
                     float o[8];
                     o[0] = bf_lo(g.x) * v0[0]; o[1] = bf_hi(g.x) * v0[1]; o[2] = bf_lo(g.y) * v0[2]; o[3] = bf_hi(g.y) * v0[3];
                     o[4] = bf_lo(g.z) * v1[0]; o[5] = bf_hi(g.z) * v1[1]; o[6] = bf_lo(g.w) * v1[2]; o[7] = bf_hi(g.w) * v1[3];
-                    if (ACCUM) { const u32x4 p = *(const u32x4*)(rowp + bj * HALF);
+                    if (ACCUM) { const u32x4 p = pq[m][bj];
                         o[0] += bf_lo(p.x); o[1] += bf_hi(p.x); o[2] += bf_lo(p.y); o[3] += bf_hi(p.y); o[4] += bf_lo(p.z); o[5] += bf_hi(p.z); o[6] += bf_lo(p.w); o[7] += bf_hi(p.w); }
                     u32x4 w; w.x = cvt_pk_bf16(o[0], o[1]); w.y = cvt_pk_bf16(o[2], o[3]); w.z = cvt_pk_bf16(o[4], o[5]); w.w = cvt_pk_bf16(o[6], o[7]);
-                    *(u32x4*)(rowp + bj * HALF) = w; }
-                asm volatile("" ::: "memory"); }
+                    *(u32x4*)(rowp + bj * HALF) = w; } }
+            asm volatile("" ::: "memory"); }
     }
 };
-struct EpiRes {
-    static constexpr bool PERM = false, AFTER_DRAIN = false;
-    const float* xres; float* z; const float* gmod0; const float* gmod1; float alpha;
-    __device__ __forceinline__ void operator()(const f32x4 (&acc)[2][2][4][2], const Unit& u, int wr, int wc, int fr, int fq) const {
-        const int row0 = u.pm * BM + wr * 64 + fr, col0 = u.pn * BM + wc * 32 + 4 * fq;
-        const float* gm = (u.pm < 64) ? gmod0 : gmod1;
-        f32x4 gv[2][2];
-#pragma unroll
-        for (int bj = 0; bj < 2; ++bj)
-#pragma unroll
-            for (int n = 0; n < 2; ++n) gv[bj][n] = *(const f32x4*)(gm + col0 + bj * HALF + n * 16);
+template <bool LN> struct EpiRes {
+    static constexpr bool PERM = true, AFTER_DRAIN = false;
+    const float* xin; bf16_t* zh; const float* stat_in; float* stat_out; const float* gamma; const float* beta; float alpha;
+    __device__ __forceinline__ void prefetch(const Unit&, int, int, int) const {}
+    __device__ __forceinline__ void init(f32x4 (&acc)[2][2][4][2], const Unit& u, int wr, int wc, int fr_, int fq_) const {
+        int fr = fr_, fq = fq_; asm volatile("" : "+v"(fr), "+v"(fq));
+        const int row0 = u.pm * BM + wr * 64 + fr, col0 = u.pn * BM + wc * 32 + 8 * fq;
+        float rs[2][4], nm[2][4];
+#pragma unroll
+        for (int ai = 0; ai < 2; ++ai) {
+#pragma unroll
+            for (int m = 0; m < 4; ++m) { rs[ai][m] = alpha; nm[ai][m] = 0.f; if (LN) row_stats(stat_in, (size_t)(row0 + ai * HALF + m * 16), fq, rs[ai][m], nm[ai][m]); }
+            asm volatile("" ::: "memory"); }
+#pragma unroll
+        for (int bj = 0; bj < 2; ++bj) { const int c = col0 + bj * HALF;
+            f32x4 ga0 = {1.f, 1.f, 1.f, 1.f}, ga1 = ga0, be0 = {0.f, 0.f, 0.f, 0.f}, be1 = be0;
+            if (LN) { ga0 = *(const f32x4*)(gamma + c) * alpha; ga1 = *(const f32x4*)(gamma + c + 4) * alpha; be0 = *(const f32x4*)(beta + c) * alpha; be1 = *(const f32x4*)(beta + c + 4) * alpha; }
+#pragma unroll
+            for (int ai = 0; ai < 2; ++ai)
+#pragma unroll
+                for (int m = 0; m < 4; ++m) { const size_t off = (size_t)(row0 + ai * HALF + m * 16) * 1024 + c;
+                    if (LN) { const u32x4 h = *(const u32x4*)(zh + off);
+                        const f32x4 z0 = {h_lo(h.x), h_hi(h.x), h_lo(h.y), h_hi(h.y)}, z1 = {h_lo(h.z), h_hi(h.z), h_lo(h.w), h_hi(h.w)};
+                        acc[ai][bj][m][0] = (z0 * rs[ai][m] + nm[ai][m]) * ga0 + be0; acc[ai][bj][m][1] = (z1 * rs[ai][m] + nm[ai][m]) * ga1 + be1; }
+                    else { acc[ai][bj][m][0] = __builtin_nontemporal_load((const f32x4*)(xin + off)) * rs[ai][m]; acc[ai][bj][m][1] = __builtin_nontemporal_load((const f32x4*)(xin + off + 4)) * rs[ai][m]; } } }
+    }
+    __device__ __forceinline__ void operator()(const f32x4 (&acc)[2][2][4][2], const Unit& u, int wr, int wc, int fr_, int fq_) const {
+        int fr = fr_, fq = fq_; asm volatile("" : "+v"(fr), "+v"(fq));
+        const int row0 = u.pm * BM + wr * 64 + fr, col0 = u.pn * BM + wc * 32 + 8 * fq;
 #pragma unroll
         for (int ai = 0; ai < 2; ++ai)
 #pragma unroll
-            for (int m = 0; m < 4; ++m) { const size_t off = (size_t)(row0 + ai * HALF + m * 16) * 1024 + col0;
-#pragma unroll
-                for (int bj = 0; bj < 2; ++bj)
-#pragma unroll
-                    for (int n = 0; n < 2; ++n) { const f32x4 xv = *(const f32x4*)(xres + off + bj * HALF + n * 16);
-                        *(f32x4*)(z + off + bj * HALF + n * 16) = xv * alpha + gv[bj][n] * acc[ai][bj][m][n]; } }
+            for (int m = 0; m < 4; ++m) { const size_t rowo = (size_t)(row0 + ai * HALF + m * 16); float s = 0.f, q = 0.f;
+#pragma unroll
+                for (int bj = 0; bj < 2; ++bj) { const size_t off = rowo * 1024 + col0 + bj * HALF; const f32x4 z0 = acc[ai][bj][m][0], z1 = acc[ai][bj][m][1];
+                    u32x4 w; w.x = pk_f16(z0[0], z0[1]); w.y = pk_f16(z0[2], z0[3]); w.z = pk_f16(z1[0], z1[1]); w.w = pk_f16(z1[2], z1[3]); *(u32x4*)(zh + off) = w;
+                    s += ((z0[0] + z0[1]) + (z0[2] + z0[3])) + ((z1[0] + z1[1]) + (z1[2] + z1[3]));
+                    q += ((z0[0] * z0[0] + z0[1] * z0[1]) + (z0[2] * z0[2] + z0[3] * z0[3])) + ((z1[0] * z1[0] + z1[1] * z1[1]) + (z1[2] * z1[2] + z1[3] * z1[3])); }
+                s += __shfl_xor(s, 16); q += __shfl_xor(q, 16); s += __shfl_xor(s, 32); q += __shfl_xor(q, 32);
+                if (fq == 0) { f32x2 o = {s, q}; *(f32x2*)(stat_out + (rowo * 16 + u.pn * 4 + wc) * 2) = o; } }
     }
 };
 struct EpiSwiGLU {
     static constexpr bool PERM = true, AFTER_DRAIN = false;
-    bf16_t* O;
-    __device__ __forceinline__ void operator()(const f32x4 (&acc)[2][2][4][2], const Unit& u, int wr, int wc, int fr, int fq) const {
+    bf16_t* O; int pm0, pm1, pm2, pm3; const float* cs; const float* bi;
+    __device__ __forceinline__ void prefetch(const Unit& u, int wid, int wc, int lane) const {
+        const int vo = (u.pm >= 64 ? 5632 : 0) + u.pn * BM + wc * 32 + (lane >> 5) * HALF + (lane & 31);
+        dma_vec(cs + vo, epi_lds(EPI_VEC) + wid * 512); dma_vec(bi + vo, epi_lds(EPI_VEC) + wid * 512 + 256);
+    }
+    __device__ __forceinline__ void init(f32x4 (&acc)[2][2][4][2], const Unit&, int, int, int, int) const {
+#pragma unroll
+        for (int a = 0; a < 2; ++a)
+#pragma unroll
+            for (int b = 0; b < 2; ++b)
+#pragma unroll
+                for (int m = 0; m < 4; ++m)
+#pragma unroll
+                    for (int n = 0; n < 2; ++n) acc[a][b][m][n] = (f32x4){0.f, 0.f, 0.f, 0.f};
+    }
+    __device__ __forceinline__ void operator()(const f32x4 (&acc)[2][2][4][2], const Unit& u, int wr, int wc, int fr_, int fq_) const {
+        int fr = fr_, fq = fq_; asm volatile("" : "+v"(fr), "+v"(fq));
         const int row0 = u.pm * BM + wr * 64 + fr, col0 = u.pn * HALF + wc * 32 + 8 * fq;
-#pragma unroll
-        for (int ai = 0; ai < 2; ++ai)
-#pragma unroll
-            for (int m = 0; m < 4; ++m) { bf16_t* rowp = O + (size_t)(row0 + ai * HALF + m * 16) * 2816 + col0;
+        f32x4 csv[2][2], biv[2][2]; float rsa[2][4], nma[2][4];
+        { const PG8_LAS unsigned char* vb = epi_lds(EPI_VEC) + (wr * 4 + wc) * 512 + 32 * fq;
+#pragma unroll
+          for (int bj = 0; bj < 2; ++bj)
+#pragma unroll
+              for (int n = 0; n < 2; ++n) { csv[bj][n] = *(const PG8_LAS f32x4*)(vb + bj * 128 + 16 * n); biv[bj][n] = *(const PG8_LAS f32x4*)(vb + 256 + bj * 128 + 16 * n); }
+          const PG8_LAS unsigned char* tb = epi_lds(EPI_TAB) + ((u.pm == pm0 ? 0 : (u.pm == pm1 ? 1 : (u.pm == pm2 ? 2 : 3))) * 256 + wr * 64 + fr) * 8;
+#pragma unroll
+          for (int ai = 0; ai < 2; ++ai)
+#pragma unroll
+              for (int m = 0; m < 4; ++m) { const f32x2 t = *(const PG8_LAS f32x2*)(tb + (ai * HALF + m * 16) * 8); rsa[ai][m] = t.x; nma[ai][m] = t.y; } }
+#pragma unroll
+        for (int ai = 0; ai < 2; ++ai) {
+#pragma unroll
+            for (int m = 0; m < 4; ++m) { const size_t row = (size_t)(row0 + ai * HALF + m * 16); bf16_t* rowp = O + row * 2816 + col0;
+                const float rstd = rsa[ai][m], nmr = nma[ai][m];
                 float o[8];
 #pragma unroll
-                for (int n = 0; n < 2; ++n)
-#pragma unroll
-                    for (int e = 0; e < 4; ++e) { const float g = acc[ai][0][m][n][e], up = acc[ai][1][m][n][e]; o[4 * n + e] = g * fast_sigmoid(g) * up; }
+                for (int n = 0; n < 2; ++n) { const f32x4 gt = acc[ai][0][m][n] * rstd + (csv[0][n] * nmr + biv[0][n]), up = acc[ai][1][m][n] * rstd + (csv[1][n] * nmr + biv[1][n]);
+#pragma unroll
+                    for (int e = 0; e < 4; ++e) o[4 * n + e] = gt[e] * fast_sigmoid(gt[e]) * up[e]; }
                 u32x4 w; w.x = cvt_pk_bf16(o[0], o[1]); w.y = cvt_pk_bf16(o[2], o[3]); w.z = cvt_pk_bf16(o[4], o[5]); w.w = cvt_pk_bf16(o[6], o[7]);
-                *(u32x4*)(rowp) = w; }
+                *(u32x4*)(rowp) = w; } }
     }
 };
 
-template <class Epi, class Sched, bool ALIGN_EPI = false, bool SP2 = false>
+template <class Epi, class Sched, bool ALIGN_EPI = false, bool SP2 = false, bool F16 = false>
 __device__ __forceinline__ void gemm_phase(PG8_LAS unsigned char* lds, const Gemm g, const Sched& S, const Epi& E) {
     int tid_ = threadIdx.x; asm volatile("" : "+v"(tid_)); const int tid = tid_, wid = __builtin_amdgcn_readfirstlane(tid >> 6), lane = tid & 63, wr = wid >> 2, wc = wid & 3, fr = lane & 15, fq = lane >> 4;
     const int K = g.K, nt = K / BK;
@@ -148,7 +267,7 @@
 #define PG8_LDA(dst, b, h) do { _Pragma("unroll") for (int m = 0; m < 4; ++m) _Pragma("unroll") for (int k = 0; k < 2; ++k) dst[m][k] = *(const PG8_LAS bf16x8*)(lds + PG8_SA(b, h) + aoff + m * 2048 + k * 1024); } while (0)
 #define PG8_LDB(dst, b, h) do { _Pragma("unroll") for (int n = 0; n < 2; ++n) _Pragma("unroll") for (int k = 0; k < 2; ++k) dst[n][k] = *(const PG8_LAS bf16x8*)(lds + PG8_SB(b, h) + boff + n * 2048 + k * 1024); } while (0)
 #define PG8_MMA(ai, bj, At, Bt) do { __builtin_amdgcn_s_setprio(1); _Pragma("unroll") for (int m = 0; m < 4; ++m) _Pragma("unroll") for (int n = 0; n < 2; ++n) _Pragma("unroll") for (int k = 0; k < 2; ++k) \
-        acc[ai][bj][m][n] = __builtin_amdgcn_mfma_f32_16x16x32_bf16(Bt[n][k], At[m][k], acc[ai][bj][m][n], 0, 0, 0); __builtin_amdgcn_s_setprio(0); } while (0)
+        acc[ai][bj][m][n] = mma16<F16>(Bt[n][k], At[m][k], acc[ai][bj][m][n]); __builtin_amdgcn_s_setprio(0); } while (0)
 #define PG8_WAIT_V(n) asm volatile("s_waitcnt vmcnt(" #n ")" ::: "memory")
 #define PG8_WAIT_L(n) asm volatile("s_waitcnt lgkmcnt(" #n ")" ::: "memory")
 #define PG8_BAR __builtin_amdgcn_s_barrier()
@@ -156,16 +275,9 @@
     Unit cur, nxt; int ui = 0;
     if (!S.next(0, cur)) return;
     f32x4 acc[2][2][4][2];
-#pragma unroll
-    for (int a = 0; a < 2; ++a)
-#pragma unroll
-        for (int b = 0; b < 2; ++b)
-#pragma unroll
-            for (int m = 0; m < 4; ++m)
-#pragma unroll
-                for (int n = 0; n < 2; ++n) acc[a][b][m][n] = (f32x4){0.f, 0.f, 0.f, 0.f};
+    E.init(acc, cur, wr, wc, fr, fq);
     bf16x8 At[4][2], B0[2][2], B1[2][2];
-    const char* cA = (const char*)g.A + (size_t)cur.pm * tstep; const char* cB = (const char*)g.Bt + (size_t)cur.pn * tstep;
+    const char* cA = (const char*)g.A + (size_t)cur.pm * tstep; const char* cB = (const char*)(cur.pm >= g.mb ? g.Bt1 : g.Bt) + (size_t)cur.pn * tstep;
     S.a_ready(cur);
     if constexpr (SP2) {
         PG8_STAGE(PG8_SB(0, 0), cB, voffB); PG8_STAGE(PG8_SB(0, 1), cB + hstep, voffB); PG8_STAGE(PG8_SA(0, 0), cA, voffA); PG8_STAGE(PG8_SA(0, 1), cA + hstep, voffA);
@@ -182,13 +294,14 @@
     }
     for (;;) {
         const bool has_next = S.next(ui + 1, nxt);
-        const char* nA = has_next ? (const char*)g.A + (size_t)nxt.pm * tstep : cA; const char* nB = has_next ? (const char*)g.Bt + (size_t)nxt.pn * tstep : cB;
+        const char* nA = has_next ? (const char*)g.A + (size_t)nxt.pm * tstep : cA; const char* nB = has_next ? (const char*)(nxt.pm >= g.mb ? g.Bt1 : g.Bt) + (size_t)nxt.pn * tstep : cB;
         for (int t = 0; t < nt; t += 2) {
             const bool last = (t == nt - 2);
             const char* a1 = cA + (size_t)(t + 1) * kstep;
             const char* a2 = last ? nA : cA + (size_t)(t + 2) * kstep; const char* b2 = last ? nB : cB + (size_t)(t + 2) * kstep;
             const char* a3 = a2 + kstep; const char* b3 = b2 + kstep;
             if (last && has_next) S.a_ready(nxt);
+            if (last) E.prefetch(cur, wid, wc, lane);
             if constexpr (SP2) {
             PG8_LDB(B0, 0, 0); PG8_LDB(B1, 0, 1); PG8_SCHED; PG8_LDA(At, 0, 0); PG8_STAGE(PG8_SA(1, 1), a1 + hstep, voffA);
             PG8_WAIT_V(8); PG8_WAIT_L(0); PG8_BAR; PG8_MMA(0, 0, At, B0); PG8_MMA(0, 1, At, B1); PG8_BAR; PG8_SCHED;
@@ -220,14 +333,7 @@
         if constexpr (ALIGN_EPI) { if (wr == 0) PG8_BAR; }
         if constexpr (!Epi::AFTER_DRAIN) { E(acc, cur, wr, wc, fr, fq); S.done(cur); }
         if (!has_next) break;
-#pragma unroll
-        for (int a = 0; a < 2; ++a)
-#pragma unroll
-            for (int b = 0; b < 2; ++b)
-#pragma unroll
-                for (int m = 0; m < 4; ++m)
-#pragma unroll
-                    for (int n = 0; n < 2; ++n) acc[a][b][m][n] = (f32x4){0.f, 0.f, 0.f, 0.f};
+        E.init(acc, nxt, wr, wc, fr, fq);
         cur = nxt; cA = nA; cB = nB; ++ui;
         if constexpr (ALIGN_EPI) { if (wr == 1) PG8_BAR; }
     }
@@ -256,7 +362,7 @@
 typedef float f32x16 __attribute__((ext_vector_type(16)));
 typedef short bf16x8 __attribute__((ext_vector_type(8)));
 typedef short v4i16_t __attribute__((ext_vector_type(4)));
-using pg8::cvt_pk_bf16; using pg8::bf_lo; using pg8::bf_hi;
+using pg8::cvt_pk_bf16; using pg8::bf_lo; using pg8::bf_hi; using pg8::pk_f16; using pg8::h_lo; using pg8::h_hi;
 
 #define XB_TMO      128
 #define XB_XCNT(j)  (256  + 64 * (j))
@@ -335,12 +441,20 @@
 constexpr size_t WS_BAR = 512 * 1024;
 constexpr size_t WS_LSE = 1 * MiB;
 constexpr size_t WS_W = 3 * MiB;
-constexpr size_t W_IN = 0, W_A = 10 * MiB, W_B = 11 * MiB, W_O = 12 * MiB, W_GU = 14 * MiB, W_D = 25 * MiB;
-constexpr size_t WS_U = 34 * MiB;
-constexpr size_t WS_YA = 98 * MiB;
-constexpr size_t WS_YB = 130 * MiB;
-constexpr size_t WS_QKVG = 146 * MiB;
-constexpr size_t WS_END = 466 * MiB;
+constexpr size_t W_IN = 0, W_IN1 = 10 * MiB, W_A = 20 * MiB, W_B = 21 * MiB, W_O = 22 * MiB, W_GU = 24 * MiB, W_GU1 = 35 * MiB, W_D = 46 * MiB;
+constexpr size_t WS_VEC = 55 * MiB;
+constexpr int VEC_LAYER = 2 * 2 * 5120 + 2 * 2 * 5632, V_CS_IN = 0, V_BI_IN = 2 * 5120, V_CS_GU = 4 * 5120, V_BI_GU = 4 * 5120 + 2 * 5632;
+constexpr size_t WS_STAT1 = 56 * MiB, WS_STAT2 = 60 * MiB;
+constexpr size_t WS_ZB = 64 * MiB;
+constexpr size_t WS_YA = 128 * MiB;
+constexpr size_t WS_YB = 160 * MiB;
+constexpr size_t WS_QKV = 176 * MiB;
+constexpr size_t WS_ZLO = 368 * MiB;
+constexpr size_t WS_OG = 432 * MiB;
+constexpr size_t WS_W2 = 496 * MiB;
+constexpr size_t W2_O1 = 0, W2_D1 = 2 * MiB;
+constexpr size_t WS_END = 504 * MiB;
+constexpr int QKVW = 3072;
 
 struct Params {
     const float *x, *c, *w_ada, *b_ada, *w_in, *sinks, *w_a, *w_b, *w_o, *ln1_g, *ln1_b, *w_gate, *w_up, *w_down, *ln2_g, *ln2_b;
@@ -380,38 +494,111 @@
     }
 }
 
+struct Fold { const float* g; const float* b; const float* m0; const float* m1; int sc, sh; };
+__device__ __forceinline__ float bf_round(float f) { unsigned u = __builtin_bit_cast(unsigned, f); u = (u + 0x7fffu + ((u >> 16) & 1u)) & 0xffff0000u; return __uint_as_float(u); }
+
+__device__ __forceinline__ void phase_vecs(const Params& P, unsigned char* lds) {
+    float* red = (float*)lds;
+    const float* mod = (const float*)(P.ws + WS_MOD);
+    float* vec = (float*)(P.ws + WS_VEC);
+    const int tid = opaque_tid(), kg = tid >> 4, cl = tid & 15;
+    for (int item = blockIdx.x; item < DEPTH * 168; item += gridDim.x) {
+        const int l = item / 168, r = item % 168;
+        const float* W; int N, j0, mat; Fold F; F.m0 = mod + (size_t)l * 12 * DM; F.m1 = F.m0 + 6 * DM;
+        if (r < 80) { mat = 0; W = P.w_in + (size_t)l * DM * INW; N = INW; j0 = r * 64; F.g = l ? P.ln2_g + (l - 1) * DM : nullptr; F.b = l ? P.ln2_b + (l - 1) * DM : nullptr; F.sc = 1 * DM; F.sh = 0; }
+        else { mat = 1 + (r - 80) / 44; W = (mat == 1 ? P.w_gate : P.w_up) + (size_t)l * DM * DFF; N = DFF; j0 = ((r - 80) % 44) * 64; F.g = P.ln1_g + l * DM; F.b = P.ln1_b + l * DM; F.sc = 4 * DM; F.sh = 3 * DM; }
+        const float* w = W + j0 + 4 * cl;
+        f32x4 a0 = {0.f, 0.f, 0.f, 0.f}, a1 = a0, a2 = a0, a3 = a0;
+#pragma unroll 4
+        for (int kk = 0; kk < 32; ++kk) { const int k = kg * 32 + kk;
+            const f32x4 wv = *(const f32x4*)(w + (size_t)k * N);
+            const float gp = F.g ? F.g[k] : 1.f, bp = F.b ? F.b[k] : 0.f;
+            const float s0 = 1.f + F.m0[F.sc + k], s1 = 1.f + F.m1[F.sc + k];
+            const float g0 = gp * s0, g1 = gp * s1, b0 = bp * s0 + F.m0[F.sh + k], b1 = bp * s1 + F.m1[F.sh + k];
+#pragma unroll
+            for (int e = 0; e < 4; ++e) { a0[e] += (float)(_Float16)(g0 * wv[e]); a1[e] += (float)(_Float16)(g1 * wv[e]); }
+            a2 += wv * b0; a3 += wv * b1; }
+        float* rp = red + (kg * 16 + cl) * 16;
+        *(f32x4*)(rp) = a0; *(f32x4*)(rp + 4) = a1; *(f32x4*)(rp + 8) = a2; *(f32x4*)(rp + 12) = a3;
+        __syncthreads();
+        if (tid < 256) { const int c2 = tid >> 4, i = tid & 15; float s = 0.f;
+#pragma unroll 8
+            for (int g = 0; g < 32; ++g) s += red[(g * 16 + c2) * 16 + i];
+            const int which = i >> 2, col = j0 + 4 * c2 + (i & 3), b = which & 1;
+            float* vl = vec + (size_t)l * VEC_LAYER;
+            if (mat == 0) vl[(which < 2 ? V_CS_IN : V_BI_IN) + b * 5120 + col] = s;
+            else { const int tr = (col >> 7) * 256 + (col & 127) + (mat == 2 ? 128 : 0); vl[(which < 2 ? V_CS_GU : V_BI_GU) + b * 5632 + tr] = s; } }
+        __syncthreads();
+    }
+}
+
 __device__ __forceinline__ unsigned f2bf(float f) { unsigned u = __builtin_bit_cast(unsigned, f); return (u + 0x7fffu + ((u >> 16) & 1u)) >> 16; }
 __device__ __forceinline__ unsigned pk2(float lo, float hi) { return f2bf(lo) | (f2bf(hi) << 16); }
-__device__ __forceinline__ void transpose_item(const float* W, int K, int N, bf16* WT, int mode, float* scr, int item, int lane) {
+template <int FOLD>
+__device__ __forceinline__ void transpose_item(const float* W, int K, int N, bf16* WT0, bf16* WT1, const Fold& F, int mode, float* scr, int item, int lane) {
     const int nblk = N / 32, kb = item / nblk, nb = item % nblk, k0 = 64 * kb, n0 = 32 * nb;
     const int drow0 = (mode == 0) ? n0 : ((n0 >> 7) * 256 + (n0 & 127) + (mode == 2 ? 128 : 0));
 #pragma unroll 8
     for (int i = 0; i < 32; ++i) { const int kk = 2 * i + (lane >> 5); scr[kk * 33 + (lane & 31)] = W[(size_t)(k0 + kk) * N + n0 + (lane & 31)]; }
+    const int c = lane & 7;
+    float g0[8], g1[8];
+    if (FOLD == 1) {
+#pragma unroll
+        for (int i = 0; i < 8; ++i) { const int k = k0 + 8 * c + i; const float gp = F.g ? F.g[k] : 1.f; g0[i] = gp * (1.f + F.m0[F.sc + k]); g1[i] = gp * (1.f + F.m1[F.sc + k]); } }
+    float h0[4], h1[4];
+    if (FOLD == 2) {
+#pragma unroll
+        for (int j = 0; j < 4; ++j) { const int n = n0 + (lane >> 3) + 8 * j; h0[j] = F.m0[F.sc + n]; h1[j] = F.m1[F.sc + n]; } }
     asm volatile("s_waitcnt lgkmcnt(0)" ::: "memory");
-    const int c = lane & 7;
 #pragma unroll
     for (int j = 0; j < 4; ++j) { const int n = (lane >> 3) + 8 * j; const float* s = scr + (8 * c) * 33 + n;
-        v4u o; o.x = pk2(s[0 * 33], s[1 * 33]); o.y = pk2(s[2 * 33], s[3 * 33]); o.z = pk2(s[4 * 33], s[5 * 33]); o.w = pk2(s[6 * 33], s[7 * 33]);
-        *(v4u*)(WT + (size_t)(drow0 + n) * K + k0 + 8 * c) = o; }
+        float v[8];
+#pragma unroll
+        for (int i = 0; i < 8; ++i) v[i] = s[i * 33];
+        if (FOLD == 2) {
+#pragma unroll
+            for (int i = 0; i < 8; ++i) { g0[i] = h0[j]; g1[i] = h1[j]; } }
+        if (FOLD == 1) {
+            v4u o; o.x = pk_f16(v[0] * g0[0], v[1] * g0[1]); o.y = pk_f16(v[2] * g0[2], v[3] * g0[3]); o.z = pk_f16(v[4] * g0[4], v[5] * g0[5]); o.w = pk_f16(v[6] * g0[6], v[7] * g0[7]);
+            *(v4u*)(WT0 + (size_t)(drow0 + n) * K + k0 + 8 * c) = o;
+            v4u p; p.x = pk_f16(v[0] * g1[0], v[1] * g1[1]); p.y = pk_f16(v[2] * g1[2], v[3] * g1[3]); p.z = pk_f16(v[4] * g1[4], v[5] * g1[5]); p.w = pk_f16(v[6] * g1[6], v[7] * g1[7]);
+            *(v4u*)(WT1 + (size_t)(drow0 + n) * K + k0 + 8 * c) = p;
+        } else if (FOLD == 2) {
+            v4u o; o.x = pk2(v[0] * g0[0], v[1] * g0[1]); o.y = pk2(v[2] * g0[2], v[3] * g0[3]); o.z = pk2(v[4] * g0[4], v[5] * g0[5]); o.w = pk2(v[6] * g0[6], v[7] * g0[7]);
+            *(v4u*)(WT0 + (size_t)(drow0 + n) * K + k0 + 8 * c) = o;
+            v4u p; p.x = pk2(v[0] * g1[0], v[1] * g1[1]); p.y = pk2(v[2] * g1[2], v[3] * g1[3]); p.z = pk2(v[4] * g1[4], v[5] * g1[5]); p.w = pk2(v[6] * g1[6], v[7] * g1[7]);
+            *(v4u*)(WT1 + (size_t)(drow0 + n) * K + k0 + 8 * c) = p;
+        } else {
+            v4u o; o.x = pk2(v[0], v[1]); o.y = pk2(v[2], v[3]); o.z = pk2(v[4], v[5]); o.w = pk2(v[6], v[7]);
+            *(v4u*)(WT0 + (size_t)(drow0 + n) * K + k0 + 8 * c) = o; } }
     asm volatile("s_waitcnt lgkmcnt(0)" ::: "memory");
 }
 __device__ __forceinline__ void phase_weights(const Params& P, int l, unsigned char* lds) {
     const int tid = opaque_tid(), lane = tid & 63, wave = tid >> 6;
     float* scr = (float*)(lds + wave * 16384);
-    bf16* Wb = (bf16*)(P.ws + WS_W);
+    unsigned char* Wb = P.ws + WS_W;
+    const float* mod = (const float*)(P.ws + WS_MOD);
+    Fold Fi, Fg, Fn{}; Fi.m0 = mod + (size_t)l * 12 * DM; Fi.m1 = Fi.m0 + 6 * DM; Fi.g = l ? P.ln2_g + (l - 1) * DM : nullptr; Fi.b = nullptr; Fi.sc = 1 * DM; Fi.sh = 0;
+    Fg = Fi; Fg.g = P.ln1_g + l * DM; Fg.sc = 4 * DM; Fg.sh = 3 * DM;
+    Fold Fo = Fi, Fd = Fi; Fo.sc = 2 * DM; Fd.sc = 5 * DM;
     constexpr int I_IN = 16 * 160, I_A = 8 * 32, I_B = 4 * 32, I_O = 16 * 32, I_G = 16 * 88, I_D = 44 * 32;
     constexpr int NITEMS = I_IN + I_A + I_B + I_O + 2 * I_G + I_D;
     const int gw = blockIdx.x * NWAVES + wave, NGW = gridDim.x * NWAVES;
     for (int it = gw; it < NITEMS; it += NGW) {
         int r = it;
-        if (r < I_IN) { transpose_item(P.w_in + (size_t)l * DM * INW, DM, INW, Wb + W_IN / 2, 0, scr, r, lane); continue; } r -= I_IN;
-        if (r < I_A) { transpose_item(P.w_a + (size_t)l * 512 * DM, 512, DM, Wb + W_A / 2, 0, scr, r, lane); continue; } r -= I_A;
-        if (r < I_B) { transpose_item(P.w_b + (size_t)l * 256 * DM, 256, DM, Wb + W_B / 2, 0, scr, r, lane); continue; } r -= I_B;
-        if (r < I_O) { transpose_item(P.w_o + (size_t)l * DM * DM, DM, DM, Wb + W_O / 2, 0, scr, r, lane); continue; } r -= I_O;
-        if (r < I_G) { transpose_item(P.w_gate + (size_t)l * DM * DFF, DM, DFF, Wb + W_GU / 2, 1, scr, r, lane); continue; } r -= I_G;
-        if (r < I_G) { transpose_item(P.w_up + (size_t)l * DM * DFF, DM, DFF, Wb + W_GU / 2, 2, scr, r, lane); continue; } r -= I_G;
-        transpose_item(P.w_down + (size_t)l * DFF * DM, DFF, DM, Wb + W_D / 2, 0, scr, r, lane);
-    }
+        if (r < I_IN) { transpose_item<1>(P.w_in + (size_t)l * DM * INW, DM, INW, (bf16*)(Wb + W_IN), (bf16*)(Wb + W_IN1), Fi, 0, scr, r, lane); continue; } r -= I_IN;
+        if (r < I_G) { transpose_item<1>(P.w_gate + (size_t)l * DM * DFF, DM, DFF, (bf16*)(Wb + W_GU), (bf16*)(Wb + W_GU1), Fg, 1, scr, r, lane); continue; } r -= I_G;
+        if (r < I_G) { transpose_item<1>(P.w_up + (size_t)l * DM * DFF, DM, DFF, (bf16*)(Wb + W_GU), (bf16*)(Wb + W_GU1), Fg, 2, scr, r, lane); continue; } r -= I_G;
+        if (r < I_A) { transpose_item<0>(P.w_a + (size_t)l * 512 * DM, 512, DM, (bf16*)(Wb + W_A), nullptr, Fn, 0, scr, r, lane); continue; } r -= I_A;
+        if (r < I_B) { transpose_item<0>(P.w_b + (size_t)l * 256 * DM, 256, DM, (bf16*)(Wb + W_B), nullptr, Fn, 0, scr, r, lane); continue; } r -= I_B;
+        if (r < I_O) { transpose_item<2>(P.w_o + (size_t)l * DM * DM, DM, DM, (bf16*)(Wb + W_O), (bf16*)(P.ws + WS_W2 + W2_O1), Fo, 0, scr, r, lane); continue; } r -= I_O;
+        transpose_item<2>(P.w_down + (size_t)l * DFF * DM, DFF, DM, (bf16*)(Wb + W_D), (bf16*)(P.ws + WS_W2 + W2_D1), Fd, 0, scr, r, lane);
+    }
+}
+
+__device__ __forceinline__ void phase_x2bf16(const float* src, bf16* dst) {
+    const int n4 = NTOK * DM / 4, nth = gridDim.x * NTHREADS;
+    for (int i = blockIdx.x * NTHREADS + opaque_tid(); i < n4 / 2; i += nth) { const f32x4 a = ((const f32x4*)src)[2 * i], c = ((const f32x4*)src)[2 * i + 1]; v4u w; w.x = pk_f16(a.x, a.y); w.y = pk_f16(a.z, a.w); w.z = pk_f16(c.x, c.y); w.w = pk_f16(c.z, c.w); ((v4u*)dst)[i] = w; }
 }
 
 template <bool DO_LN, bool WRITE_X, bool WRITE_U>
@@ -444,50 +631,91 @@
     }
 }
 
+__device__ __forceinline__ void phase_final_ln(const bf16* zh, float* out, const float* gamma, const float* beta) {
+    const int tid = opaque_tid(), lane = tid & 63, wave = tid >> 6;
+    const int gw = blockIdx.x * NWAVES + wave, NGW = gridDim.x * NWAVES;
+    for (int m = gw; m < NTOK; m += NGW) {
+        const v4u* hr = (const v4u*)(zh + (size_t)m * DM) + lane;
+        f32x4 v[4]; float s = 0.f;
+#pragma unroll
+        for (int j = 0; j < 2; ++j) { const v4u h = hr[64 * j];
+            v[2 * j] = (f32x4){h_lo(h.x), h_hi(h.x), h_lo(h.y), h_hi(h.y)}; v[2 * j + 1] = (f32x4){h_lo(h.z), h_hi(h.z), h_lo(h.w), h_hi(h.w)}; }
+#pragma unroll
+        for (int j = 0; j < 4; ++j) s += (v[j].x + v[j].y) + (v[j].z + v[j].w);
+        const float mean = wave_sum(s) * (1.f / DM); float s2 = 0.f;
+#pragma unroll
+        for (int j = 0; j < 4; ++j) { v[j] = v[j] - mean; s2 += (v[j].x * v[j].x + v[j].y * v[j].y) + (v[j].z * v[j].z + v[j].w * v[j].w); }
+        const float rstd = 1.f / sqrtf(wave_sum(s2) * (1.f / DM) + LN_EPS);
+        f32x4* xo = (f32x4*)(out + (size_t)m * DM);
+#pragma unroll
+        for (int j = 0; j < 4; ++j) { const int e4 = (j >> 1) * 128 + 2 * lane + (j & 1);
+            const f32x4 g = ((const f32x4*)gamma)[e4], b = ((const f32x4*)beta)[e4]; xo[e4] = v[j] * rstd * g + b; }
+    }
+}
+
 constexpr int KV_STRIDE = 144;
 constexpr int KV_ROWS = 384;
+constexpr int V_STRIDE = 192;
 constexpr int LDS_K = 0, LDS_V = KV_ROWS * KV_STRIDE;
 __device__ __forceinline__ v4i16_t tr_read(const LAS unsigned char* p) { return __builtin_amdgcn_ds_read_tr16_b64_v4i16((LAS v4i16_t*)p); }
 
+struct AttnU { int b, d, r, n0, nrows, kcol, vcol, qcol, q0, sidx, maxdist, opitch, ocol, lse_idx; int is_a; };
+__device__ __forceinline__ AttnU attn_decode(int u, int wave) {
+    AttnU A;
+    if (u < 1536) {
+        const int blk = u & 63, t = u >> 6; A.b = t / 12; const int g = (t % 12) >> 2, j = t & 3;
+        A.d = 1 << (2 * g); const int nblk = 64 >> (2 * g); A.r = blk / nblk; A.n0 = (blk % nblk) * 256; A.nrows = 384;
+        A.kcol = KB_OFF + g * 256 + j * 64; A.vcol = VB_OFF + g * 256 + j * 64; A.qcol = QB_OFF + g * 256 + j * 64; A.q0 = A.n0 + 32 * wave;
+        A.sidx = 8 + 4 * g + j; A.maxdist = 128; A.opitch = 768; A.ocol = g * 256 + j * 64; A.lse_idx = g * 4 + j; A.is_a = 0;
+    } else {
+        const int ua = u - 1536, blk = ua & 255, t = ua >> 8; A.b = t >> 1; const int kvh = t & 1; A.d = 1; A.r = 0; A.n0 = blk * 64; A.nrows = 192;
+        A.kcol = KA_OFF + kvh * 64; A.vcol = VA_OFF + kvh * 64; const int head = kvh * 4 + (wave >> 1); A.qcol = QA_OFF + head * 64; A.q0 = A.n0 + 32 * (wave & 1);
+        A.sidx = head; A.maxdist = 127; A.opitch = 512; A.ocol = head * 64; A.lse_idx = -1; A.is_a = 1;
+    }
+    return A;
+}
+__device__ __forceinline__ void attn_prefetch(const AttnU& A, const bf16* QKVG, int tid, int r32, int hi, v4u (&kr)[6], v4u (&vr)[6], bf16x8 (&qf)[4]) {
+    { const size_t qtok = (size_t)A.b * SEQ + A.r + (size_t)A.d * (A.q0 + r32); const bf16* qp = QKVG + qtok * QKVW + A.qcol + 8 * hi;
+#pragma unroll
+      for (int d0 = 0; d0 < 4; ++d0) qf[d0] = *(const bf16x8*)(qp + 16 * d0); }
+#pragma unroll
+    for (int it = 0; it < 6; ++it) { const int c = tid + it * NTHREADS; const int R = c >> 3, ch = c & 7; const int kn = A.n0 - 128 + R;
+        kr[it] = (v4u){0u, 0u, 0u, 0u}; vr[it] = (v4u){0u, 0u, 0u, 0u};
+        if (R < A.nrows && kn >= 0) { const bf16* src = QKVG + ((size_t)A.b * SEQ + A.r + (size_t)A.d * kn) * QKVW + 8 * ch; kr[it] = *(const v4u*)(src + A.kcol); vr[it] = *(const v4u*)(src + A.vcol); } }
+}
+#define ATT_BAR() do { asm volatile("s_waitcnt lgkmcnt(0)" ::: "memory"); __builtin_amdgcn_s_barrier(); asm volatile("" ::: "memory"); } while (0)
 __device__ __forceinline__ void phase_attention(const Params& P, int layer, LAS unsigned char* lds) {
     const int tid = opaque_tid(), lane = tid & 63, wave = __builtin_amdgcn_readfirstlane(tid >> 6), r32 = lane & 31, hi = lane >> 5;
-    const bf16* QKVG = (const bf16*)(P.ws + WS_QKVG);
-    bf16* OG = (bf16*)(P.ws + WS_U);
+    const bf16* QKVG = (const bf16*)(P.ws + WS_QKV);
+    bf16* OG = (bf16*)(P.ws + WS_OG);
     bf16* YA = (bf16*)(P.ws + WS_YA);
     float* LSE = (float*)(P.ws + WS_LSE);
-    for (int u = blockIdx.x; u < 2560; u += gridDim.x) {
-        int b, d, r, n0, nrows, kcol, vcol, qcol, q0, sidx, maxdist, opitch, ocol; bf16* obase; float m_init, l_init; int lse_idx = -1;
-        if (u < 1536) {
-            const int blk = u & 63, t = u >> 6; b = t / 12; const int g = (t % 12) >> 2, j = t & 3;
-            d = 1 << (2 * g); const int nblk = 64 >> (2 * g); r = blk / nblk; n0 = (blk % nblk) * 256; nrows = 384;
-            kcol = KB_OFF + g * 256 + j * 64; vcol = VB_OFF + g * 256 + j * 64; qcol = QB_OFF + g * 256 + j * 64; q0 = n0 + 32 * wave;
-            sidx = 8 + 4 * g + j; maxdist = 128; obase = OG; opitch = 768; ocol = g * 256 + j * 64; m_init = -1e30f; l_init = 0.f; lse_idx = g * 4 + j;
-        } else {
-            const int ua = u - 1536, blk = ua & 255, t = ua >> 8; b = t >> 1; const int kvh = t & 1; d = 1; r = 0; n0 = blk * 64; nrows = 192;
-            kcol = KA_OFF + kvh * 64; vcol = VA_OFF + kvh * 64; const int head = kvh * 4 + (wave >> 1); qcol = QA_OFF + head * 64; q0 = n0 + 32 * (wave & 1);
-            sidx = head; maxdist = 127; obase = YA; opitch = 512; ocol = head * 64; m_init = P.sinks[layer * 8 + head] * LOG2E; l_init = (hi == 0) ? 1.f : 0.f;
-        }
-        const float slope2 = exp2f(-8.0f * (float)(sidx + 1) / 20.0f) * (float)d * LOG2E;
+    const int G = gridDim.x;
+    const float sink_lane = P.sinks[layer * 8 + (lane & 7)];
+    v4u kr[6], vr[6]; bf16x8 qn[4];
+    AttnU N = attn_decode(blockIdx.x, wave);
+    if ((int)blockIdx.x < 2560) attn_prefetch(N, QKVG, tid, r32, hi, kr, vr, qn);
+    for (int u = blockIdx.x; u < 2560; u += G) {
+        const AttnU A = N;
         bf16x8 qf[4];
-        { const size_t qtok = (size_t)b * SEQ + r + (size_t)d * (q0 + r32); const bf16* qp = QKVG + qtok * INW + qcol + 8 * hi;
-#pragma unroll
-          for (int d0 = 0; d0 < 4; ++d0) qf[d0] = *(const bf16x8*)(qp + 16 * d0); }
-        { v4u kr[6], vr[6];
-#pragma unroll
-          for (int it = 0; it < 6; ++it) { const int c = tid + it * NTHREADS; const int R = c >> 3, ch = c & 7; const int kn = n0 - 128 + R;
-              kr[it] = (v4u){0u, 0u, 0u, 0u}; vr[it] = (v4u){0u, 0u, 0u, 0u};
-              if (R < nrows && kn >= 0) { const bf16* src = QKVG + ((size_t)b * SEQ + r + (size_t)d * kn) * INW + 8 * ch; kr[it] = *(const v4u*)(src + kcol); vr[it] = *(const v4u*)(src + vcol); } }
-#pragma unroll
-          for (int it = 0; it < 6; ++it) { const int c = tid + it * NTHREADS; const int R = c >> 3, ch = c & 7;
-              if (R < nrows) { *(LAS v4u*)(lds + LDS_K + R * KV_STRIDE + 16 * ch) = kr[it]; *(LAS v4u*)(lds + LDS_V + R * KV_STRIDE + 16 * ch) = vr[it]; } } }
-        __syncthreads();
+#pragma unroll
+        for (int d0 = 0; d0 < 4; ++d0) qf[d0] = qn[d0];
+#pragma unroll
+        for (int it = 0; it < 6; ++it) { const int c = tid + it * NTHREADS; const int R = c >> 3, ch = c & 7;
+            if (R < A.nrows) { *(LAS v4u*)(lds + LDS_K + R * KV_STRIDE + 16 * ch) = kr[it]; *(LAS v4u*)(lds + LDS_V + R * V_STRIDE + 16 * ch) = vr[it]; } }
+        ATT_BAR();
+        if (u + G < 2560) { N = attn_decode(u + G, wave); attn_prefetch(N, QKVG, tid, r32, hi, kr, vr, qn); }
+        const int b = A.b, d = A.d, r = A.r, n0 = A.n0, q0 = A.q0, maxdist = A.maxdist, lse_idx = A.lse_idx;
+        const float m_init = A.is_a ? __uint_as_float(__builtin_amdgcn_readlane(__float_as_uint(sink_lane), A.sidx & 7)) * LOG2E : -1e30f, l_init = (A.is_a && hi == 0) ? 1.f : 0.f;
+        bf16* obase = A.is_a ? YA : OG; const int opitch = A.opitch, ocol = A.ocol;
+        const float slope2 = exp2f(-8.0f * (float)(A.sidx + 1) / 20.0f) * (float)d * LOG2E;
         float m = m_init, l = l_init; f32x16 o0, o1;
 #pragma unroll
         for (int i = 0; i < 16; ++i) { o0[i] = 0.f; o1[i] = 0.f; }
         const int rowb = q0 - n0;
         const int kappa = (r32 & ~12) | ((r32 & 4) << 1) | ((r32 & 8) >> 1);
         const LAS unsigned char* kbase = lds + LDS_K + (rowb + kappa) * KV_STRIDE + 16 * hi;
-        const LAS unsigned char* vbase = lds + LDS_V + (rowb + 8 * hi + ((lane & 15) >> 2)) * KV_STRIDE + (16 * ((lane >> 4) & 1) + 4 * (lane & 3)) * 2;
+        const LAS unsigned char* vbase = lds + LDS_V + (rowb + 8 * hi + ((lane & 15) >> 2)) * V_STRIDE + (16 * ((lane >> 4) & 1) + 4 * (lane & 3)) * 2;
 #pragma unroll 1
         for (int jt = 0; jt < 5; ++jt) {
             f32x16 S;
@@ -497,10 +725,16 @@
             for (int d0 = 0; d0 < 4; ++d0) { const bf16x8 kf = *(const LAS bf16x8*)(kbase + jt * 32 * KV_STRIDE + 32 * d0); S = __builtin_amdgcn_mfma_f32_32x32x16_bf16(kf, qf[d0], S, 0, 0, 0); }
             const int dist0 = r32 + 128 - 32 * jt - 8 * hi, kn0 = q0 - 128 + 32 * jt + 8 * hi;
             float mx = -INFINITY;
-#pragma unroll
-            for (int i = 0; i < 16; ++i) { const int off = (i & 7) + 16 * (i >> 3); const int dist = dist0 - off, key = kn0 + off;
-                const bool valid = (dist >= 0) && (dist <= maxdist) && (key >= 0);
-                S[i] = valid ? (S[i] - slope2 * (float)dist) : -INFINITY; mx = fmaxf(mx, S[i]); }
+            if (jt == 0 || jt == 4 || q0 - 128 + 32 * jt < 0) {
+#pragma unroll
+                for (int i = 0; i < 16; ++i) { const int off = (i & 7) + 16 * (i >> 3); const int dist = dist0 - off, key = kn0 + off;
+                    const bool valid = (dist >= 0) && (dist <= maxdist) && (key >= 0);
+                    S[i] = valid ? (S[i] - slope2 * (float)dist) : -INFINITY; mx = fmaxf(mx, S[i]); }
+            } else {
+                const float base = -slope2 * (float)dist0;
+#pragma unroll
+                for (int i = 0; i < 16; ++i) { const float off = (float)((i & 7) + 16 * (i >> 3)); S[i] = (S[i] + base) + slope2 * off; mx = fmaxf(mx, S[i]); }
+            }
             mx = fmaxf(mx, __shfl_xor(mx, 32));
             const float mn = fmaxf(m, mx), alpha = __builtin_amdgcn_exp2f(m - mn); m = mn;
             float ls = 0.f;
@@ -515,8 +749,8 @@
                 pf[s] = __builtin_bit_cast(bf16x8, w); }
 #pragma unroll
             for (int s = 0; s < 2; ++s) {
-                const LAS unsigned char* vp = vbase + (jt * 32 + 16 * s) * KV_STRIDE;
-                const v4i16_t a0 = tr_read(vp), a1 = tr_read(vp + 4 * KV_STRIDE), b0 = tr_read(vp + 64), b1 = tr_read(vp + 4 * KV_STRIDE + 64);
+                const LAS unsigned char* vp = vbase + (jt * 32 + 16 * s) * V_STRIDE;
+                const v4i16_t a0 = tr_read(vp), a1 = tr_read(vp + 4 * V_STRIDE), b0 = tr_read(vp + 64), b1 = tr_read(vp + 4 * V_STRIDE + 64);
                 const bf16x8 vf0 = (bf16x8){a0[0], a0[1], a0[2], a0[3], a1[0], a1[1], a1[2], a1[3]};
                 const bf16x8 vf1 = (bf16x8){b0[0], b0[1], b0[2], b0[3], b1[0], b1[1], b1[2], b1[3]};
                 o0 = __builtin_amdgcn_mfma_f32_32x32x16_bf16(vf0, pf[s], o0, 0, 0, 0);
@@ -532,12 +766,13 @@
               w1.x = cvt_pk_bf16(o1[4 * g4] * inv, o1[4 * g4 + 1] * inv); w1.y = cvt_pk_bf16(o1[4 * g4 + 2] * inv, o1[4 * g4 + 3] * inv);
               *(v2u*)(op + 8 * g4) = w0; *(v2u*)(op + 32 + 8 * g4) = w1; }
           if (lse_idx >= 0 && hi == 0) LSE[otok * 12 + lse_idx] = m + __builtin_amdgcn_logf(l); }
-        __syncthreads();
-    }
-}
-
+        ATT_BAR();
+    }
+}
+
+#undef ATT_BAR
 __device__ __forceinline__ void phase_combine(const Params& P) {
-    const bf16* OG = (const bf16*)(P.ws + WS_U); bf16* YB = (bf16*)(P.ws + WS_YB); const float* LSE = (const float*)(P.ws + WS_LSE);
+    const bf16* OG = (const bf16*)(P.ws + WS_OG); bf16* YB = (bf16*)(P.ws + WS_YB); const float* LSE = (const float*)(P.ws + WS_LSE);
     const int nth = gridDim.x * NTHREADS;
     for (int idx = blockIdx.x * NTHREADS + opaque_tid(); idx < NTOK * 32; idx += nth) {
         const int tok = idx >> 5, ch = idx & 31, j = ch >> 3;
@@ -556,44 +791,64 @@
     }
 }
 
-template <int l> __device__ __forceinline__ void layer_body(const Params& P, const XcdBarrier& bar, unsigned char* lds, LAS unsigned char* L, int G, int bid, float* mod, bf16* Wb, bf16* U, bf16* YA, bf16* YB, bf16* QKVG) {
-        const float* modl = mod + (size_t)l * 2 * 6 * DM;
-        { pg8::Gemm g{U, Wb + W_IN / 2, NTOK, INW, DM}; pg8::StaticOrder S; S.init(NTOK, INW, G, bid);
-          pg8::EpiIn E{QKVG, QSCALE};
-          pg8::gemm_phase<pg8::EpiIn, pg8::StaticOrder, true, true>(L, g, S, E); }
-        xcd_barrier(bar);
-        phase_attention(P, l, L);
-        xcd_barrier(bar);
-        phase_combine(P);
-        xcd_barrier(bar);
-        { pg8::Gemm g{YA, Wb + W_A / 2, NTOK, DM, 512}; pg8::StaticOrder S; S.init(NTOK, DM, G, bid);
-          pg8::EpiGate<false> E{U, QKVG, GA_OFF};
-          pg8::gemm_phase<pg8::EpiGate<false>, pg8::StaticOrder, true, true>(L, g, S, E); }
-        { pg8::Gemm g{YB, Wb + W_B / 2, NTOK, DM, 256}; pg8::StaticOrder S; S.init(NTOK, DM, G, bid);
-          pg8::EpiGate<true> E{U, QKVG, GB_OFF};
-          pg8::gemm_phase<pg8::EpiGate<true>, pg8::StaticOrder, true, true>(L, g, S, E); }
-        xcd_barrier(bar);
-        { pg8::Gemm g{U, Wb + W_O / 2, NTOK, DM, DM}; pg8::StaticOrder S; S.init(NTOK, DM, G, bid);
-          pg8::EpiRes E{l == 0 ? P.x : P.out, P.out, modl + 2 * DM, modl + 6 * DM + 2 * DM, DN_ALPHA};
-          pg8::gemm_phase<pg8::EpiRes, pg8::StaticOrder, true, true>(L, g, S, E); }
-        xcd_barrier(bar);
-        phase_rows<true, true, true>(P.out, P.out, U, P.ln1_g + l * DM, P.ln1_b + l * DM, modl, 4 * DM, 3 * DM);
-        xcd_barrier(bar);
-        { pg8::Gemm g{U, Wb + W_GU / 2, NTOK, NGU, DM}; pg8::StaticOrder S; S.init(NTOK, NGU, G, bid);
-          pg8::EpiSwiGLU E{QKVG};
-          pg8::gemm_phase<pg8::EpiSwiGLU, pg8::StaticOrder, true, true>(L, g, S, E); }
-        xcd_barrier(bar);
-        { pg8::Gemm g{QKVG, Wb + W_D / 2, NTOK, DM, DFF}; pg8::StaticOrder S; S.init(NTOK, DM, G, bid);
-          pg8::EpiRes E{P.out, P.out, modl + 5 * DM, modl + 6 * DM + 5 * DM, DN_ALPHA};
-          pg8::gemm_phase<pg8::EpiRes, pg8::StaticOrder, true, true>(L, g, S, E); }
-        xcd_barrier(bar);
-        if (l + 1 < DEPTH) {
-            phase_rows<true, true, true>(P.out, P.out, U, P.ln2_g + l * DM, P.ln2_b + l * DM, modl + 2 * 6 * DM, 1 * DM, 0 * DM);
-            phase_weights(P, l + 1, lds);
-            xcd_barrier(bar);
-        } else {
-            phase_rows<true, true, false>(P.out, P.out, nullptr, P.ln2_g + l * DM, P.ln2_b + l * DM, nullptr, 0, 0);
-        }
+template <bool LN> __device__ __forceinline__ pg8::PanelSlots stage_row_stats(const pg8::StaticOrder& S, const float* stat, LAS unsigned char* L) {
+    int p0 = -1, p1 = -1, p2 = -1, p3 = -1, ns = 0;
+    pg8::Unit u;
+    for (int i = 0; S.next(i, u); ++i) { const int pm = u.pm; if (pm == p0 || pm == p1 || pm == p2 || pm == p3) continue;
+        p3 = (ns == 3) ? pm : p3; p2 = (ns == 2) ? pm : p2; p1 = (ns == 1) ? pm : p1; p0 = (ns == 0) ? pm : p0; ++ns; }
+    pg8::PanelSlots ps; ps.pm0 = p0; ps.pm1 = p1; ps.pm2 = p2; ps.pm3 = p3;
+    if (LN) {
+        const int tid = opaque_tid();
+        for (int idx = tid; idx < ns * 256; idx += NTHREADS) { const int sl = idx >> 8, r = idx & 255; const int pm = sl == 0 ? ps.pm0 : (sl == 1 ? ps.pm1 : (sl == 2 ? ps.pm2 : ps.pm3));
+            const f32x4* p = (const f32x4*)(stat + ((size_t)pm * 256 + r) * 32); float sm = 0.f, q = 0.f;
+#pragma unroll
+            for (int j = 0; j < 8; ++j) { const f32x4 a = p[j]; sm += a[0] + a[2]; q += a[1] + a[3]; }
+            const float mean = sm * (1.0f / 1024.0f), var = q * (1.0f / 1024.0f) - mean * mean, rstd = __builtin_amdgcn_rsqf(var + 1e-5f);
+            typedef float f32x2v __attribute__((ext_vector_type(2)));
+            *(LAS f32x2v*)(L + pg8::EPI_TAB + idx * 8) = (f32x2v){rstd, -rstd * mean}; }
+        __syncthreads();
+    }
+    return ps;
+}
+
+template <int l> __device__ __forceinline__ void layer_body(const Params& P, const XcdBarrier& bar, unsigned char* lds, LAS unsigned char* L, int G, int bid) {
+    unsigned char* ws = P.ws;
+    const float* modl = (const float*)(ws + WS_MOD) + (size_t)l * 2 * 6 * DM;
+    const float* vecl = (const float*)(ws + WS_VEC) + (size_t)l * VEC_LAYER;
+    bf16* ZB = (bf16*)(ws + WS_ZB); bf16* YA = (bf16*)(ws + WS_YA); bf16* YB = (bf16*)(ws + WS_YB); bf16* QKV = (bf16*)(ws + WS_QKV); bf16* GATES = (bf16*)P.out; bf16* ZLO = (bf16*)(ws + WS_ZLO);
+    bf16* MERGED = QKV; bf16* H = QKV;
+    float* STAT1 = (float*)(ws + WS_STAT1); float* STAT2 = (float*)(ws + WS_STAT2);
+    { pg8::Gemm g{ZB, (const bf16*)(ws + WS_W + W_IN), NTOK, INW, DM, (const bf16*)(ws + WS_W + W_IN1), 64}; pg8::StaticOrder S; S.init(NTOK, INW, G, bid);
+      const pg8::PanelSlots ps = stage_row_stats<(l > 0)>(S, STAT2, L);
+      pg8::EpiIn<(l > 0)> E{QKV, GATES, QSCALE, ps.pm0, ps.pm1, ps.pm2, ps.pm3, vecl + V_CS_IN, vecl + V_BI_IN};
+      pg8::gemm_phase<pg8::EpiIn<(l > 0)>, pg8::StaticOrder, true, true, true>(L, g, S, E); }
+    xcd_barrier(bar);
+    phase_attention(P, l, L);
+    xcd_barrier(bar);
+    phase_combine(P);
+    xcd_barrier(bar);
+    { const bf16* w = (const bf16*)(ws + WS_W + W_A); pg8::Gemm g{YA, w, NTOK, DM, 512, w, 1 << 30}; pg8::StaticOrder S; S.init(NTOK, DM, G, bid);
+      pg8::EpiGate<false> E{MERGED, GATES, 0};
+      pg8::gemm_phase<pg8::EpiGate<false>, pg8::StaticOrder, true, true>(L, g, S, E); }
+    { const bf16* w = (const bf16*)(ws + WS_W + W_B); pg8::Gemm g{YB, w, NTOK, DM, 256, w, 1 << 30}; pg8::StaticOrder S; S.init(NTOK, DM, G, bid);
+      pg8::EpiGate<true> E{MERGED, GATES, 1024};
+      pg8::gemm_phase<pg8::EpiGate<true>, pg8::StaticOrder, true, true>(L, g, S, E); }
+    xcd_barrier(bar);
+    { pg8::Gemm g{MERGED, (const bf16*)(ws + WS_W + W_O), NTOK, DM, DM, (const bf16*)(ws + WS_W2 + W2_O1), 64}; pg8::StaticOrder S; S.init(NTOK, DM, G, bid);
+      pg8::EpiRes<(l > 0)> E{P.x, ZB, STAT2, STAT1, P.ln2_g + (l > 0 ? l - 1 : 0) * DM, P.ln2_b + (l > 0 ? l - 1 : 0) * DM, DN_ALPHA};
+      pg8::gemm_phase<pg8::EpiRes<(l > 0)>, pg8::StaticOrder, true, true>(L, g, S, E); }
+    xcd_barrier(bar);
+    { pg8::Gemm g{ZB, (const bf16*)(ws + WS_W + W_GU), NTOK, NGU, DM, (const bf16*)(ws + WS_W + W_GU1), 64}; pg8::StaticOrder S; S.init(NTOK, NGU, G, bid);
+      const pg8::PanelSlots ps = stage_row_stats<true>(S, STAT1, L);
+      pg8::EpiSwiGLU E{H, ps.pm0, ps.pm1, ps.pm2, ps.pm3, vecl + V_CS_GU, vecl + V_BI_GU};
+      pg8::gemm_phase<pg8::EpiSwiGLU, pg8::StaticOrder, true, true, true>(L, g, S, E); }
+    xcd_barrier(bar);
+    { pg8::Gemm g{H, (const bf16*)(ws + WS_W + W_D), NTOK, DM, DFF, (const bf16*)(ws + WS_W2 + W2_D1), 64}; pg8::StaticOrder S; S.init(NTOK, DM, G, bid);
+      pg8::EpiRes<true> E{P.x, ZB, STAT1, STAT2, P.ln1_g + l * DM, P.ln1_b + l * DM, DN_ALPHA};
+      pg8::gemm_phase<pg8::EpiRes<true>, pg8::StaticOrder, true, true>(L, g, S, E); }
+    xcd_barrier(bar);
+    if (l + 1 < DEPTH) { phase_weights(P, l + 1, lds); xcd_barrier(bar); }
+    else phase_final_ln(ZB, P.out, P.ln2_g + l * DM, P.ln2_b + l * DM);
 }
 
 __global__ void __launch_bounds__(NTHREADS, 2) fwd_megakernel(Params P) {
@@ -602,26 +857,22 @@
     LAS unsigned char* L = (LAS unsigned char*)lds;
     const int G = gridDim.x, bid = blockIdx.x;
     unsigned char* ws = P.ws;
-    float* mod = (float*)(ws + WS_MOD);
-    bf16* Wb = (bf16*)(ws + WS_W);
-    bf16* U = (bf16*)(ws + WS_U); bf16* YA = (bf16*)(ws + WS_YA); bf16* YB = (bf16*)(ws + WS_YB); bf16* QKVG = (bf16*)(ws + WS_QKVG);
-
     unsigned* barw = (unsigned*)(ws + WS_BAR);
     if (bid == 0) for (int i = threadIdx.x; i < XCD_BAR_WORDS; i += NTHREADS) __hip_atomic_store(barw + i, 0u, __ATOMIC_RELAXED, __HIP_MEMORY_SCOPE_AGENT);
     volatile LAS unsigned* MISC = (volatile LAS unsigned*)(L + MISC_OFF);
     if (threadIdx.x < 32) MISC[threadIdx.x] = 0u;
     __syncthreads();
     phase_mods(P, lds);
-    phase_weights(P, 0, lds);
+    phase_x2bf16(P.x, (bf16*)(ws + WS_ZB));
     grid.sync();
     const XcdBarrier bar = xcd_barrier_post(barw, MISC + 8);
-    phase_rows<false, false, true>(P.x, nullptr, U, nullptr, nullptr, mod, 1 * DM, 0 * DM);
+    phase_vecs(P, lds);
+    phase_weights(P, 0, lds);
     xcd_barrier(bar);
-
-    layer_body<0>(P, bar, lds, L, G, bid, mod, Wb, U, YA, YB, QKVG);
-    layer_body<1>(P, bar, lds, L, G, bid, mod, Wb, U, YA, YB, QKVG);
-    layer_body<2>(P, bar, lds, L, G, bid, mod, Wb, U, YA, YB, QKVG);
-    layer_body<3>(P, bar, lds, L, G, bid, mod, Wb, U, YA, YB, QKVG);
+    layer_body<0>(P, bar, lds, L, G, bid);
+    layer_body<1>(P, bar, lds, L, G, bid);
+    layer_body<2>(P, bar, lds, L, G, bid);
+    layer_body<3>(P, bar, lds, L, G, bid);
 }
 
 extern "C" void kernel_launch(void* const* d_in, const int* in_sizes, int n_in, void* d_out, int out_size, void* d_ws, size_t ws_size, hipStream_t stream) {
```

New measurement: 5.119 ms. 1.06x faster.
